# Kernel optimization log

Hardware: AMD Instinct MI355X
Metric: run time of the kernel (lower is better)

## Reference

```python
"""Hybrid diffusion / flow-matching backbone: DEPTH interleaved layers over latent tokens with a context prefix.

Layer i uses token mixer (i mod 2): 0 = multi-scale centred pooling mixer (PoolFormer style),
1 = multi-head latent attention (DeepSeek-V3 style, low-rank q and kv, decoupled 2-D axial rotary key).
Each mixer branch carries a SiLU gate path (Mamba-block style) instead of a separate channel mixer.
Sandwich RMSNorm around every sub-layer, adaLN shift/scale/gate from SiLU(c) (latent) or SiLU(c_ctx) (context).
Context tokens share all layer weights, read only context tokens; latent tokens read context + latent.

Inputs:  x (BATCH, SEQ, D_MODEL), c (BATCH, D_MODEL), ctx (BATCH, CTX_LEN, D_MODEL), c_ctx (D_MODEL,), weights.
Output:  latent stream (BATCH, SEQ, D_MODEL).
"""
import jax, jax.numpy as jnp
from jax import lax

D_MODEL = 2048
BATCH = 8
SEQ = 2048
DEPTH = 2

GRID_W = 64
CTX_LEN = 256
N_MIXERS = 2
N_POOL_LAYERS = (DEPTH + N_MIXERS - 1) // N_MIXERS
N_MLA_LAYERS = DEPTH // N_MIXERS
POOL_WIDTH = D_MODEL
POOL_GROUPS = 4
POOL_GROUP_DIM = POOL_WIDTH // POOL_GROUPS
POOL_WINDOWS = (2, 4, 8, 16)
MLA_HEADS = 16
Q_LORA_RANK = 512
KV_LORA_RANK = 512
QK_NOPE_DIM = 128
QK_ROPE_DIM = 64
V_HEAD_DIM = 128
MLA_WIDTH = MLA_HEADS * V_HEAD_DIM
MLA_IN_WIDTH = Q_LORA_RANK + KV_LORA_RANK + QK_ROPE_DIM + MLA_WIDTH
MLA_SCALE = (QK_NOPE_DIM + QK_ROPE_DIM) ** -0.5
ROPE_BASE = 10000.0
Q_BLOCK = 128
NORM_EPS = 1e-6


def rms_norm(x, g):
    xf = x.astype(jnp.float32)
    y = xf * lax.rsqrt(jnp.mean(xf * xf, axis=-1, keepdims=True) + NORM_EPS)
    return (y * g.astype(jnp.float32)).astype(x.dtype)


def centred_multiscale_pool(u):
    """u (B, L, G, Cg): group g averages over a centred window POOL_WINDOWS[g] (valid positions only),
    via prefix sums, minus the token itself."""
    L = u.shape[1]
    uf = u.astype(jnp.float32)
    cs = jnp.concatenate([jnp.zeros_like(uf[:, :1]), jnp.cumsum(uf, axis=1)], axis=1)
    win = jnp.array(POOL_WINDOWS, dtype=jnp.int32)
    left = win // 2
    right = win - 1 - left
    t = jnp.arange(L, dtype=jnp.int32)[:, None]
    hi = jnp.minimum(t + right + 1, L)
    lo = jnp.maximum(t - left, 0)
    g = jnp.arange(POOL_GROUPS, dtype=jnp.int32)[None, :]
    s = cs[:, hi, g] - cs[:, lo, g]
    mean = s / (hi - lo).astype(jnp.float32)[None, :, :, None]
    return (mean - uf).astype(u.dtype)


def pool_branch(h, w_in, w_grp, b_grp, scale, w_out):
    """h (B, L, D) -> (B, L, D). One sequence (context or latent) pooled on its own."""
    B, L, _ = h.shape
    u, gate = jnp.split(h @ w_in, 2, axis=-1)
    p = centred_multiscale_pool(u.reshape(B, L, POOL_GROUPS, POOL_GROUP_DIM))
    p = jnp.einsum('blgc,gcd->blgd', p, w_grp) + b_grp
    y = p.reshape(B, L, POOL_WIDTH) * scale
    return (y * jax.nn.silu(gate)) @ w_out


def axial_rope_tables(L):
    """2-D axial rotary tables for a flattened grid of ROWS x GRID_W tokens: (L, 2, QK_ROPE_DIM//4)."""
    rows = L // GRID_W
    row = jnp.repeat(jnp.arange(rows, dtype=jnp.float32), GRID_W)
    col = jnp.tile(jnp.arange(GRID_W, dtype=jnp.float32), rows)
    n = QK_ROPE_DIM // 4
    freqs = ROPE_BASE ** (-jnp.arange(n, dtype=jnp.float32) / n)
    ang = jnp.stack([row[:, None] * freqs, col[:, None] * freqs], axis=1)
    return jnp.cos(ang), jnp.sin(ang)


def apply_axial_rope(x, cos, sin):
    """x (..., QK_ROPE_DIM): first half rotated by row angle, second half by column angle."""
    xs = x.reshape(x.shape[:-1] + (2, 2, QK_ROPE_DIM // 4))
    x1, x2 = xs[..., 0, :], xs[..., 1, :]
    cos = cos.astype(x.dtype)
    sin = sin.astype(x.dtype)
    out = jnp.stack([x1 * cos - x2 * sin, x1 * sin + x2 * cos], axis=-2)
    return out.reshape(x.shape)


def mla_project(h, w_in, q_norm, kv_norm, w_uq, w_ukv, rope):
    B, L, _ = h.shape
    proj = h @ w_in
    c_q, c_kv, k_r, gate = jnp.split(
        proj, [Q_LORA_RANK, Q_LORA_RANK + KV_LORA_RANK, Q_LORA_RANK + KV_LORA_RANK + QK_ROPE_DIM], axis=-1)
    q = (rms_norm(c_q, q_norm) @ w_uq).reshape(B, L, MLA_HEADS, QK_NOPE_DIM + QK_ROPE_DIM)
    q_nope, q_rope = q[..., :QK_NOPE_DIM], q[..., QK_NOPE_DIM:]
    kv = (rms_norm(c_kv, kv_norm) @ w_ukv).reshape(B, L, MLA_HEADS, QK_NOPE_DIM + V_HEAD_DIM)
    k_nope, v = kv[..., :QK_NOPE_DIM], kv[..., QK_NOPE_DIM:]
    if rope is not None:
        cos, sin = rope
        q_rope = apply_axial_rope(q_rope, cos[:, None], sin[:, None])
        k_r = apply_axial_rope(k_r, cos, sin)
    return q_nope, q_rope, k_nope, k_r, v, gate


def mla_attend(q_nope, q_rope, k_nope, k_rope, v):
    """q (B, Lq, H, .), k_nope/v (B, Lk, H, .), k_rope (B, Lk, R) -> (B, Lq, H, V)."""
    s = (jnp.einsum('bqhd,bkhd->bhqk', q_nope, k_nope)
         + jnp.einsum('bqhr,bkr->bhqk', q_rope, k_rope)).astype(jnp.float32) * MLA_SCALE
    p = jax.nn.softmax(s, axis=-1).astype(v.dtype)
    return jnp.einsum('bhqk,bkhd->bqhd', p, v)


def blocked_mla_attend(q_nope, q_rope, k_nope, k_rope, v):
    """Sweep Q_BLOCK-query blocks; every block sees all keys. Returns (B, L, H*V)."""
    B, L, H, _ = q_nope.shape
    nb = L // Q_BLOCK
    qn = q_nope.reshape(B, nb, Q_BLOCK, H, QK_NOPE_DIM).transpose(1, 0, 2, 3, 4)
    qr = q_rope.reshape(B, nb, Q_BLOCK, H, QK_ROPE_DIM).transpose(1, 0, 2, 3, 4)
    out = lax.map(lambda qb: mla_attend(qb[0], qb[1], k_nope, k_rope, v), (qn, qr))
    return out.transpose(1, 0, 2, 3, 4).reshape(B, L, H * V_HEAD_DIM)


def mla_branch(h_lat, h_ctx, w_in, q_norm, kv_norm, w_uq, w_ukv, w_out, need_ctx_out):
    L = h_lat.shape[1]
    rope = axial_rope_tables(L)
    qn_l, qr_l, kn_l, kr_l, v_l, g_l = mla_project(h_lat, w_in, q_norm, kv_norm, w_uq, w_ukv, rope)
    qn_c, qr_c, kn_c, kr_c, v_c, g_c = mla_project(h_ctx, w_in, q_norm, kv_norm, w_uq, w_ukv, None)
    kn = jnp.concatenate([kn_c, kn_l], axis=1)
    kr = jnp.concatenate([kr_c, kr_l], axis=1)
    v = jnp.concatenate([v_c, v_l], axis=1)
    o_lat = blocked_mla_attend(qn_l, qr_l, kn, kr, v)
    y_lat = (o_lat * jax.nn.silu(g_l)) @ w_out
    if not need_ctx_out:
        return y_lat, None
    B, Lc = h_ctx.shape[:2]
    o_ctx = mla_attend(qn_c, qr_c, kn_c, kr_c, v_c).reshape(B, Lc, MLA_WIDTH)
    y_ctx = (o_ctx * jax.nn.silu(g_c)) @ w_out
    return y_lat, y_ctx


def setup_inputs(seed: int = 0) -> dict:
    key = jax.random.key(seed)
    ks = jax.random.split(key, 20)
    nrm = jax.random.normal
    f32 = jnp.float32
    return {
        "x": nrm(ks[0], (BATCH, SEQ, D_MODEL), f32),
        "c": nrm(ks[1], (BATCH, D_MODEL), f32),
        "ctx": nrm(ks[2], (BATCH, CTX_LEN, D_MODEL), f32),
        "c_ctx": nrm(ks[3], (D_MODEL,), f32),
        "ada_w": nrm(ks[4], (DEPTH, D_MODEL, 3 * D_MODEL), f32) * D_MODEL ** -0.5,
        "ada_b": nrm(ks[5], (DEPTH, 3 * D_MODEL), f32) * 0.01,
        "pre_norm": 1.0 + 0.1 * nrm(ks[6], (DEPTH, D_MODEL), f32),
        "post_norm": 1.0 + 0.1 * nrm(ks[7], (DEPTH, D_MODEL), f32),
        "pool_w_in": nrm(ks[8], (N_POOL_LAYERS, D_MODEL, 2 * POOL_WIDTH), f32) * D_MODEL ** -0.5,
        "pool_w_grp": nrm(ks[9], (N_POOL_LAYERS, POOL_GROUPS, POOL_GROUP_DIM, POOL_GROUP_DIM), f32) * POOL_GROUP_DIM ** -0.5,
        "pool_b_grp": nrm(ks[10], (N_POOL_LAYERS, POOL_GROUPS, POOL_GROUP_DIM), f32) * 0.01,
        "pool_scale": 1.0 + 0.1 * nrm(ks[11], (N_POOL_LAYERS, POOL_WIDTH), f32),
        "pool_w_out": nrm(ks[12], (N_POOL_LAYERS, POOL_WIDTH, D_MODEL), f32) * POOL_WIDTH ** -0.5,
        "mla_w_in": nrm(ks[13], (N_MLA_LAYERS, D_MODEL, MLA_IN_WIDTH), f32) * D_MODEL ** -0.5,
        "mla_q_norm": 1.0 + 0.1 * nrm(ks[14], (N_MLA_LAYERS, Q_LORA_RANK), f32),
        "mla_kv_norm": 1.0 + 0.1 * nrm(ks[15], (N_MLA_LAYERS, KV_LORA_RANK), f32),
        "mla_w_uq": nrm(ks[16], (N_MLA_LAYERS, Q_LORA_RANK, MLA_HEADS * (QK_NOPE_DIM + QK_ROPE_DIM)), f32) * Q_LORA_RANK ** -0.5,
        "mla_w_ukv": nrm(ks[17], (N_MLA_LAYERS, KV_LORA_RANK, MLA_HEADS * (QK_NOPE_DIM + V_HEAD_DIM)), f32) * KV_LORA_RANK ** -0.5,
        "mla_w_out": nrm(ks[18], (N_MLA_LAYERS, MLA_WIDTH, D_MODEL), f32) * MLA_WIDTH ** -0.5,
    }


def reference(x, c, ctx, c_ctx, ada_w, ada_b, pre_norm, post_norm,
              pool_w_in, pool_w_grp, pool_b_grp, pool_scale, pool_w_out,
              mla_w_in, mla_q_norm, mla_kv_norm, mla_w_uq, mla_w_ukv, mla_w_out):
    for i in range(DEPTH):
        last = i == DEPTH - 1
        j = i // N_MIXERS
        is_pool = (i % N_MIXERS) == 0
        need_ctx_out = not last
        need_ctx_in = need_ctx_out or not is_pool
        shift, scale, gate = jnp.split(jax.nn.silu(c) @ ada_w[i] + ada_b[i], 3, axis=-1)
        h_lat = rms_norm(x, pre_norm[i]) * (1 + scale[:, None]) + shift[:, None]
        h_ctx = None
        gate_c = None
        if need_ctx_in:
            shift_c, scale_c, gate_c = jnp.split(jax.nn.silu(c_ctx) @ ada_w[i] + ada_b[i], 3, axis=-1)
            h_ctx = rms_norm(ctx, pre_norm[i]) * (1 + scale_c) + shift_c
        if is_pool:
            y_lat = pool_branch(h_lat, pool_w_in[j], pool_w_grp[j], pool_b_grp[j], pool_scale[j], pool_w_out[j])
            y_ctx = (pool_branch(h_ctx, pool_w_in[j], pool_w_grp[j], pool_b_grp[j], pool_scale[j], pool_w_out[j])
                     if need_ctx_out else None)
        else:
            y_lat, y_ctx = mla_branch(h_lat, h_ctx, mla_w_in[j], mla_q_norm[j], mla_kv_norm[j],
                                      mla_w_uq[j], mla_w_ukv[j], mla_w_out[j], need_ctx_out)
        x = x + gate[:, None] * rms_norm(y_lat, post_norm[i])
        if need_ctx_out:
            ctx = ctx + gate_c * rms_norm(y_ctx, post_norm[i])
    return x
```

## Files before the change

kernel.hip:

```cpp
#include <hip/hip_runtime.h>
#include <hip/hip_cooperative_groups.h>
#include <hip/hip_bf16.h>
#include <cstdio>
#include <cstdint>
namespace cg = cooperative_groups;

#ifndef MK_N_LAUNCHES
#define MK_N_LAUNCHES 1
#endif

#define LAS __attribute__((address_space(3)))
typedef unsigned short bf16_t;
typedef short bf16x8 __attribute__((ext_vector_type(8)));
typedef short s16x4 __attribute__((ext_vector_type(4)));
typedef float f32x4 __attribute__((ext_vector_type(4)));
typedef float f32x2 __attribute__((ext_vector_type(2)));
typedef float f32x16 __attribute__((ext_vector_type(16)));
typedef unsigned u32x4 __attribute__((ext_vector_type(4)));
typedef unsigned u32x2 __attribute__((ext_vector_type(2)));

constexpr int DM = 2048, NB = 8, SEQ = 2048, CTXL = 256;
constexpr int ML = NB * SEQ, MC = NB * CTXL, MT = ML + MC;
constexpr int NMLA = 3328;
constexpr float EPS = 1e-6f;
constexpr float QSCALE = 0.07216878364870322f * 1.4426950408889634f;

constexpr size_t MiB = 1u << 20;
constexpr size_t WS_MOD = 0;
constexpr size_t WS_SSQ = 512 * 1024;
constexpr size_t WS_BAR = 768 * 1024;
constexpr size_t CTL_ZERO_BYTES = 1 * MiB;
constexpr size_t WS_TAB = 1 * MiB;
constexpr size_t WS_WIN = 2 * MiB, WS_WG = 18 * MiB, WS_WOUT = 20 * MiB, WS_WMLA = 28 * MiB, WS_WUQ = 41 * MiB, WS_WUKV = 44 * MiB, WS_WMO = 48 * MiB;
constexpr size_t WS_H = 64 * MiB, WS_SG = 136 * MiB, WS_Z = 208 * MiB, WS_Y = 280 * MiB, WS_U = 352 * MiB, WS_P = 424 * MiB;
constexpr size_t WS_Q = 352 * MiB, WS_CQ = 448 * MiB, WS_CKV = 466 * MiB, WS_KR = 484 * MiB, WS_KN = WS_H, WS_V = WS_Y;
constexpr size_t WS_END = 496 * MiB;

__device__ __forceinline__ unsigned cvt_pk_bf16(float lo, float hi) { unsigned r; asm volatile("v_cvt_pk_bf16_f32 %0, %1, %2" : "=v"(r) : "v"(lo), "v"(hi)); return r; }
__device__ __forceinline__ float bf_lo(unsigned w) { return __uint_as_float(w << 16); }
__device__ __forceinline__ float bf_hi(unsigned w) { return __uint_as_float(w & 0xffff0000u); }
__device__ __forceinline__ float silu_f(float v) { return v * __builtin_amdgcn_rcpf(1.f + __builtin_amdgcn_exp2f(-1.4426950408889634f * v)); }
__device__ __forceinline__ float wave_sum(float v) {
#pragma unroll
    for (int o = 1; o < 64; o <<= 1) v += __shfl_xor(v, o);
    return v;
}

namespace pg8 {
constexpr int BM = 256, BK = 64, HALF = 128, HTB = HALF * BK * 2, STAGE_BYTES = 8 * HTB, NXCD = 8, WGM = 8;
__host__ __device__ __forceinline__ int lds_byte(int r, int c) { const int st = (r >> 4) * 2 + (c >> 5), rr = r & 15, cc = c & 31, ob = rr * 64 + cc * 2; return st * 1024 + (ob ^ (((ob >> 9) & 1) << 5)); }
__host__ __device__ __forceinline__ void stage_rc(int b, int& R, int& C) { const int st = b / 1024, sb = b % 1024, swz = sb ^ (((sb >> 9) & 1) << 5); R = (st >> 1) * 16 + swz / 64; C = (st & 1) * 32 + (swz % 64) / 2; }
__host__ __device__ __forceinline__ int perm32(int rho) { const int n = rho >> 4, i = rho & 15; return 8 * (i >> 2) + 4 * n + (i & 3); }

struct Unit { int pm, pn; };
struct Gemm { const bf16_t* A; const bf16_t* Bt; int M, N, K, lda, ldb, agrp; };

struct StaticOrder {
    int nM, nN, nwg, G, c;
    __host__ __device__ void init(int M, int N, int G_, int c_) { nM = M / BM; nN = N / BM; nwg = nM * nN; G = G_; c = c_; }
    __host__ __device__ bool next(int i, Unit& u) const {
        const long L = (long)i * G + c; if (L >= nwg) return false;
        int wgid = (int)L; { const int q = nwg / NXCD, r = nwg % NXCD, xcd = wgid % NXCD, off = wgid / NXCD; wgid = (xcd < r ? xcd * (q + 1) : r * (q + 1) + (xcd - r) * q) + off; }
        const int nig = WGM * nN, gid = wgid / nig, fm = gid * WGM, gsz = (nM - fm) < WGM ? (nM - fm) : WGM;
        u.pm = fm + ((wgid % nig) % gsz); u.pn = (wgid % nig) / gsz; return true;
    }
};

template <class Epi>
__device__ __forceinline__ void gemm_phase(LAS unsigned char* lds, const Gemm g, const StaticOrder& S, const Epi& E) {
    const int tid = threadIdx.x, wid = __builtin_amdgcn_readfirstlane(tid >> 6), lane = tid & 63, wr = wid >> 2, wc = wid & 3, fr = lane & 15, fq = lane >> 4;
    const int K = g.K, nt = K / BK;
    unsigned voffA[2], voffB[2];
#pragma unroll
    for (int i = 0; i < 2; ++i) { int R, C; stage_rc(tid * 16 + i * 8192, R, C); const int Rb = Epi::PERM ? ((R & ~31) + perm32(R & 31)) : R;
        voffA[i] = (unsigned)(R * g.lda + C) * 2u; voffB[i] = (unsigned)(Rb * g.ldb + C) * 2u; }
    const size_t kstep = (size_t)(BK * 2);
    const size_t hsA = (size_t)HALF * g.lda * 2, hsB = (size_t)HALF * g.ldb * 2;
    const size_t tsA = 2 * hsA, tsB = 2 * hsB;
    const unsigned ldsw = (unsigned)wid * 1024u;
    const int aoff = lds_byte(wr * 64 + fr, fq * 8), boff = lds_byte(wc * 32 + fr, fq * 8);
#define PG8_SA(b, h) (((b) * 2 + (h)) * HTB)
#define PG8_SB(b, h) ((4 + (b) * 2 + (h)) * HTB)
#define PG8_STAGE(bufoff, gbase, voff) do { _Pragma("unroll") for (int _i = 0; _i < 2; ++_i) \
        __builtin_amdgcn_global_load_lds((const unsigned*)((const char*)(gbase) + (voff)[_i]), (LAS unsigned*)(lds + (bufoff) + ldsw + _i * 8192), 16, 0, 0); } while (0)
#define PG8_LDA(dst, b, h) do { _Pragma("unroll") for (int m = 0; m < 4; ++m) _Pragma("unroll") for (int k = 0; k < 2; ++k) dst[m][k] = *(const LAS bf16x8*)(lds + PG8_SA(b, h) + aoff + m * 2048 + k * 1024); } while (0)
#define PG8_LDB(dst, b, h) do { _Pragma("unroll") for (int n = 0; n < 2; ++n) _Pragma("unroll") for (int k = 0; k < 2; ++k) dst[n][k] = *(const LAS bf16x8*)(lds + PG8_SB(b, h) + boff + n * 2048 + k * 1024); } while (0)
#define PG8_MMA(ai, bj, At, Bt) do { __builtin_amdgcn_s_setprio(1); _Pragma("unroll") for (int m = 0; m < 4; ++m) _Pragma("unroll") for (int n = 0; n < 2; ++n) _Pragma("unroll") for (int k = 0; k < 2; ++k) \
        acc[ai][bj][m][n] = __builtin_amdgcn_mfma_f32_16x16x32_bf16(Bt[n][k], At[m][k], acc[ai][bj][m][n], 0, 0, 0); __builtin_amdgcn_s_setprio(0); } while (0)
#define PG8_WAIT_V(n) asm volatile("s_waitcnt vmcnt(" #n ")" ::: "memory")
#define PG8_WAIT_L(n) asm volatile("s_waitcnt lgkmcnt(" #n ")" ::: "memory")
#define PG8_BAR __builtin_amdgcn_s_barrier()
#define PG8_SCHED __builtin_amdgcn_sched_barrier(0)
#define PG8_AOFF(u) ((g.agrp > 0) ? (size_t)((u).pn / g.agrp) * (size_t)K * 2 : (size_t)0)
    Unit cur, nxt; int ui = 0;
    if (!S.next(0, cur)) return;
    f32x4 acc[2][2][4][2];
#pragma unroll
    for (int a = 0; a < 2; ++a)
#pragma unroll
        for (int b = 0; b < 2; ++b)
#pragma unroll
            for (int m = 0; m < 4; ++m)
#pragma unroll
                for (int n = 0; n < 2; ++n) acc[a][b][m][n] = (f32x4){0.f, 0.f, 0.f, 0.f};
    bf16x8 At[4][2], B0[2][2], B1[2][2];
    const char* cA = (const char*)g.A + (size_t)cur.pm * tsA + PG8_AOFF(cur); const char* cB = (const char*)g.Bt + (size_t)cur.pn * tsB;
    PG8_STAGE(PG8_SB(0, 0), cB, voffB); PG8_STAGE(PG8_SB(0, 1), cB + hsB, voffB); PG8_STAGE(PG8_SA(0, 0), cA, voffA); PG8_STAGE(PG8_SA(0, 1), cA + hsA, voffA);
    if (wr == 1) PG8_BAR;
    PG8_WAIT_V(2); PG8_BAR;
    PG8_STAGE(PG8_SB(1, 0), cB + kstep, voffB); PG8_STAGE(PG8_SA(1, 0), cA + kstep, voffA); PG8_STAGE(PG8_SB(1, 1), cB + hsB + kstep, voffB);
    PG8_WAIT_V(6); PG8_BAR;
    for (;;) {
        const bool has_next = S.next(ui + 1, nxt);
        const char* nA = has_next ? (const char*)g.A + (size_t)nxt.pm * tsA + PG8_AOFF(nxt) : cA; const char* nB = has_next ? (const char*)g.Bt + (size_t)nxt.pn * tsB : cB;
        for (int t = 0; t < nt; t += 2) {
            const bool last = (t == nt - 2);
            const char* a1 = cA + (size_t)(t + 1) * kstep;
            const char* a2 = last ? nA : cA + (size_t)(t + 2) * kstep; const char* b2 = last ? nB : cB + (size_t)(t + 2) * kstep;
            const char* a3 = a2 + kstep; const char* b3 = b2 + kstep;
            PG8_LDB(B0, 0, 0); PG8_LDB(B1, 0, 1); PG8_SCHED; PG8_LDA(At, 0, 0); PG8_STAGE(PG8_SA(1, 1), a1 + hsA, voffA);
            PG8_WAIT_V(8); PG8_WAIT_L(0); PG8_BAR; PG8_MMA(0, 0, At, B0); PG8_MMA(0, 1, At, B1); PG8_BAR; PG8_SCHED;
            PG8_LDA(At, 0, 1); PG8_STAGE(PG8_SB(0, 0), b2, voffB); PG8_STAGE(PG8_SB(0, 1), b2 + hsB, voffB); PG8_STAGE(PG8_SA(0, 0), a2, voffA);
            PG8_WAIT_V(8); PG8_WAIT_L(0); PG8_BAR; PG8_MMA(1, 0, At, B0); PG8_MMA(1, 1, At, B1); PG8_BAR; PG8_SCHED;
            PG8_LDB(B0, 1, 0); PG8_LDB(B1, 1, 1); PG8_SCHED; PG8_LDA(At, 1, 0); PG8_STAGE(PG8_SA(0, 1), a2 + hsA, voffA);
            PG8_WAIT_V(8); PG8_WAIT_L(0); PG8_BAR; PG8_MMA(0, 0, At, B0); PG8_MMA(0, 1, At, B1); PG8_BAR; PG8_SCHED;
            PG8_LDA(At, 1, 1); PG8_STAGE(PG8_SB(1, 0), b3, voffB); PG8_STAGE(PG8_SB(1, 1), b3 + hsB, voffB); PG8_STAGE(PG8_SA(1, 0), a3, voffA);
            PG8_WAIT_V(8); PG8_WAIT_L(0); PG8_BAR; PG8_MMA(1, 0, At, B0); PG8_MMA(1, 1, At, B1); PG8_BAR; PG8_SCHED;
        }
        if (wr == 0) PG8_BAR;
        E(acc, cur, wr, wc, fr, fq);
        if (!has_next) break;
#pragma unroll
        for (int a = 0; a < 2; ++a)
#pragma unroll
            for (int b = 0; b < 2; ++b)
#pragma unroll
                for (int m = 0; m < 4; ++m)
#pragma unroll
                    for (int n = 0; n < 2; ++n) acc[a][b][m][n] = (f32x4){0.f, 0.f, 0.f, 0.f};
        cur = nxt; cA = nA; cB = nB; ++ui;
        if (wr == 1) PG8_BAR;
    }
    PG8_WAIT_V(0);
    PG8_BAR;
#undef PG8_SA
#undef PG8_SB
#undef PG8_STAGE
#undef PG8_LDA
#undef PG8_LDB
#undef PG8_MMA
#undef PG8_WAIT_V
#undef PG8_WAIT_L
#undef PG8_BAR
#undef PG8_SCHED
#undef PG8_AOFF
}

__device__ __forceinline__ u32x4 pack8(f32x4 v0, f32x4 v1) { u32x4 w; w.x = cvt_pk_bf16(v0[0], v0[1]); w.y = cvt_pk_bf16(v0[2], v0[3]); w.z = cvt_pk_bf16(v1[0], v1[1]); w.w = cvt_pk_bf16(v1[2], v1[3]); return w; }
__device__ __forceinline__ f32x4 silu4(f32x4 v) { return (f32x4){silu_f(v[0]), silu_f(v[1]), silu_f(v[2]), silu_f(v[3])}; }

struct EpiPlain {
    static constexpr bool PERM = true;
    bf16_t* O; int ldc;
    __device__ __forceinline__ void operator()(const f32x4 (&acc)[2][2][4][2], const Unit& u, int wr, int wc, int fr, int fq) const {
        const int row0 = u.pm * BM + wr * 64 + fr, col0 = u.pn * BM + wc * 32 + 8 * fq;
#pragma unroll
        for (int ai = 0; ai < 2; ++ai)
#pragma unroll
            for (int m = 0; m < 4; ++m) { bf16_t* rowp = O + (size_t)(row0 + ai * HALF + m * 16) * ldc + col0;
#pragma unroll
                for (int bj = 0; bj < 2; ++bj) *(u32x4*)(rowp + bj * HALF) = pack8(acc[ai][bj][m][0], acc[ai][bj][m][1]); }
    }
};
struct EpiPoolIn {
    static constexpr bool PERM = true;
    bf16_t* U; bf16_t* SG;
    __device__ __forceinline__ void operator()(const f32x4 (&acc)[2][2][4][2], const Unit& u, int wr, int wc, int fr, int fq) const {
        const int t = u.pn >> 3; bf16_t* base = t ? SG : U;
        const int row0 = u.pm * BM + wr * 64 + fr, col0 = (u.pn & 7) * BM + wc * 32 + 8 * fq;
#pragma unroll
        for (int ai = 0; ai < 2; ++ai)
#pragma unroll
            for (int m = 0; m < 4; ++m) { bf16_t* rowp = base + (size_t)(row0 + ai * HALF + m * 16) * DM + col0;
#pragma unroll
                for (int bj = 0; bj < 2; ++bj) { f32x4 v0 = acc[ai][bj][m][0], v1 = acc[ai][bj][m][1];
                    if (t) { v0 = silu4(v0); v1 = silu4(v1); }
                    *(u32x4*)(rowp + bj * HALF) = pack8(v0, v1); } }
    }
};
struct EpiGrp {
    static constexpr bool PERM = true;
    const bf16_t* SG; bf16_t* Z; const float* bias; const float* scale;
    __device__ __forceinline__ void operator()(const f32x4 (&acc)[2][2][4][2], const Unit& u, int wr, int wc, int fr, int fq) const {
        const int row0 = u.pm * BM + wr * 64 + fr, col0 = u.pn * BM + wc * 32 + 8 * fq;
        f32x4 bv[2][2], sv[2][2];
#pragma unroll
        for (int bj = 0; bj < 2; ++bj)
#pragma unroll
            for (int n = 0; n < 2; ++n) { bv[bj][n] = *(const f32x4*)(bias + col0 + bj * HALF + 4 * n); sv[bj][n] = *(const f32x4*)(scale + col0 + bj * HALF + 4 * n); }
#pragma unroll
        for (int ai = 0; ai < 2; ++ai)
#pragma unroll
            for (int m = 0; m < 4; ++m) { const size_t off = (size_t)(row0 + ai * HALF + m * 16) * DM + col0;
#pragma unroll
                for (int bj = 0; bj < 2; ++bj) { const u32x4 gw = *(const u32x4*)(SG + off + bj * HALF);
                    f32x4 v0 = (acc[ai][bj][m][0] + bv[bj][0]) * sv[bj][0], v1 = (acc[ai][bj][m][1] + bv[bj][1]) * sv[bj][1];
                    v0 = v0 * (f32x4){bf_lo(gw.x), bf_hi(gw.x), bf_lo(gw.y), bf_hi(gw.y)}; v1 = v1 * (f32x4){bf_lo(gw.z), bf_hi(gw.z), bf_lo(gw.w), bf_hi(gw.w)};
                    *(u32x4*)(Z + off + bj * HALF) = pack8(v0, v1); } }
    }
};
struct EpiMlaIn {
    static constexpr bool PERM = true;
    bf16_t *CQ, *CKV, *KR, *SG; float* ssq; const f32x2* tab;
    __device__ __forceinline__ void operator()(const f32x4 (&acc)[2][2][4][2], const Unit& u, int wr, int wc, int fr, int fq) const {
        const int pn = u.pn, row0 = u.pm * BM + wr * 64 + fr;
        if (pn < 4) {
            bf16_t* base = pn < 2 ? CQ : CKV; float* ss = ssq + (pn < 2 ? 0 : MT);
            const int col0 = (pn & 1) * BM + wc * 32 + 8 * fq;
#pragma unroll
            for (int ai = 0; ai < 2; ++ai)
#pragma unroll
                for (int m = 0; m < 4; ++m) { const int row = row0 + ai * HALF + m * 16; bf16_t* rowp = base + (size_t)row * 512 + col0; float s = 0.f;
#pragma unroll
                    for (int bj = 0; bj < 2; ++bj) { const f32x4 v0 = acc[ai][bj][m][0], v1 = acc[ai][bj][m][1];
                        s += (v0[0] * v0[0] + v0[1] * v0[1]) + (v0[2] * v0[2] + v0[3] * v0[3]) + (v1[0] * v1[0] + v1[1] * v1[1]) + (v1[2] * v1[2] + v1[3] * v1[3]);
                        *(u32x4*)(rowp + bj * HALF) = pack8(v0, v1); }
                    s += __shfl_xor(s, 16); s += __shfl_xor(s, 32);
                    if (fq == 0) atomicAdd(ss + row, s); }
        } else if (pn < 12) {
            if (u.pm < ML / BM) {
                const int col0 = (pn - 4) * BM + wc * 32 + 8 * fq;
#pragma unroll
                for (int ai = 0; ai < 2; ++ai)
#pragma unroll
                    for (int m = 0; m < 4; ++m) { bf16_t* rowp = SG + (size_t)(row0 + ai * HALF + m * 16) * DM + col0;
#pragma unroll
                        for (int bj = 0; bj < 2; ++bj) *(u32x4*)(rowp + bj * HALF) = pack8(silu4(acc[ai][bj][m][0]), silu4(acc[ai][bj][m][1])); }
            }
        } else {
            if (wc < 2) {
                const bool lat = u.pm < ML / BM;
#pragma unroll
                for (int ai = 0; ai < 2; ++ai)
#pragma unroll
                    for (int m = 0; m < 4; ++m) { const int row = row0 + ai * HALF + m * 16;
                        f32x4 v0 = acc[ai][0][m][0], v1 = acc[ai][0][m][1];
                        if (lat) {
                            const int t = row & (SEQ - 1), pos = wc == 0 ? (t >> 6) : (t & 63);
                            const f32x2* tp = tab + pos * 16 + 8 * (fq & 1);
                            f32x4 p0, p1;
#pragma unroll
                            for (int j = 0; j < 4; ++j) { p0[j] = __shfl_xor(v0[j], 32); p1[j] = __shfl_xor(v1[j], 32); }
                            const bool first = fq < 2;
#pragma unroll
                            for (int j = 0; j < 4; ++j) { const f32x2 c0 = tp[j], c1 = tp[4 + j];
                                v0[j] = first ? (v0[j] * c0.x - p0[j] * c0.y) : (p0[j] * c0.y + v0[j] * c0.x);
                                v1[j] = first ? (v1[j] * c1.x - p1[j] * c1.y) : (p1[j] * c1.y + v1[j] * c1.x); }
                        }
                        *(u32x4*)(KR + (size_t)row * 64 + wc * 32 + 8 * fq) = pack8(v0, v1); }
            }
        }
    }
};
struct EpiQ {
    static constexpr bool PERM = false;
    bf16_t* Q; const float* ssq; const f32x2* tab;
    __device__ __forceinline__ void operator()(const f32x4 (&acc)[2][2][4][2], const Unit& u, int wr, int wc, int fr, int fq) const {
        const int row0 = u.pm * BM + wr * 64 + fr;
#pragma unroll
        for (int ai = 0; ai < 2; ++ai)
#pragma unroll
            for (int m = 0; m < 4; ++m) { const int row = row0 + ai * HALF + m * 16; const float rs = __builtin_amdgcn_rsqf(ssq[row] * (1.f / 512.f) + EPS) * QSCALE; const int t = row & (SEQ - 1);
#pragma unroll
                for (int bj = 0; bj < 2; ++bj) { const int gcol = u.pn * 8 + bj * 4 + wc, hg = gcol % 6;
                    f32x4 x1 = acc[ai][bj][m][0] * rs, x2 = acc[ai][bj][m][1] * rs;
                    if (hg >= 4) { const int pos = hg == 4 ? (t >> 6) : (t & 63); const f32x2* tp = tab + pos * 16 + 4 * fq;
#pragma unroll
                        for (int j = 0; j < 4; ++j) { const f32x2 cs = tp[j]; const float a = x1[j], b = x2[j]; x1[j] = a * cs.x - b * cs.y; x2[j] = a * cs.y + b * cs.x; } }
                    bf16_t* p = Q + (size_t)row * 3072 + gcol * 32 + 4 * fq;
                    u32x2 w0, w1; w0.x = cvt_pk_bf16(x1[0], x1[1]); w0.y = cvt_pk_bf16(x1[2], x1[3]); w1.x = cvt_pk_bf16(x2[0], x2[1]); w1.y = cvt_pk_bf16(x2[2], x2[3]);
                    *(u32x2*)p = w0; *(u32x2*)(p + 16) = w1; } }
    }
};
struct EpiKV {
    static constexpr bool PERM = true;
    bf16_t* KN; bf16_t* V; const float* ssq;
    __device__ __forceinline__ void operator()(const f32x4 (&acc)[2][2][4][2], const Unit& u, int wr, int wc, int fr, int fq) const {
        const int row0 = u.pm * BM + wr * 64 + fr, col0 = u.pn * 128 + wc * 32 + 8 * fq;
#pragma unroll
        for (int ai = 0; ai < 2; ++ai)
#pragma unroll
            for (int m = 0; m < 4; ++m) { const int row = row0 + ai * HALF + m * 16; const float rs = __builtin_amdgcn_rsqf(ssq[row] * (1.f / 512.f) + EPS);
                *(u32x4*)(KN + (size_t)row * DM + col0) = pack8(acc[ai][0][m][0] * rs, acc[ai][0][m][1] * rs);
                *(u32x4*)(V + (size_t)row * DM + col0) = pack8(acc[ai][1][m][0] * rs, acc[ai][1][m][1] * rs); }
    }
};
}

namespace att {
constexpr int NW = 8, QBLK = 32, KVBLK = 64, NT = (CTXL + SEQ) / KVBLK;
constexpr int SHM_V = KVBLK * 128 * 2, SHM_K = KVBLK * 192 * 2;
#ifndef ATT_NQREG
#define ATT_NQREG 12
#endif
constexpr int NQREG = ATT_NQREG, SHM_QR = (12 - NQREG) * 8192, SHM_ATTN = 3 * SHM_V + 3 * SHM_K + NW * 64 * 4 + SHM_QR + NW * 4096;
constexpr float THRL = 8.f * 1.4426950408889634f;
#define KSWZ(row, colB) ((row) * 384 + ((colB) ^ (((row) & 7) << 4)))
#define SBAR() __builtin_amdgcn_sched_barrier(0)
__device__ __forceinline__ int crow(int r, int hi) { return (r & 3) + 8 * (r >> 2) + 4 * hi; }
__device__ __forceinline__ void partialSM(f32x16& p0, f32x16& p1, float& m_reg, float& mn, float& alpha) {
  float pmax = p0[0];
#pragma unroll
  for (int r = 1; r < 16; ++r) pmax = fmaxf(pmax, p0[r]);
#pragma unroll
  for (int r = 0; r < 16; ++r) pmax = fmaxf(pmax, p1[r]);
  { auto rr = __builtin_amdgcn_permlane32_swap(__float_as_uint(pmax), __float_as_uint(pmax), false, false);
    pmax = fmaxf(__uint_as_float(rr[0]), __uint_as_float(rr[1])); }
  if (__builtin_expect(__all(pmax - m_reg <= THRL), 1)) { mn = m_reg; alpha = 1.f; }
  else { mn = fmaxf(m_reg, pmax); alpha = __builtin_amdgcn_exp2f(m_reg - mn); m_reg = mn; }
#pragma unroll
  for (int r = 0; r < 16; ++r) p0[r] = p0[r] - mn;
#pragma unroll
  for (int r = 0; r < 16; ++r) p1[r] = p1[r] - mn;
#pragma unroll
  for (int r = 0; r < 16; ++r) p0[r] = __builtin_amdgcn_exp2f(p0[r]);
}
__device__ __forceinline__ void finishSM(f32x16& p0, f32x16& p1, float alpha, float& l_reg, bf16x8& pa0, bf16x8& pa1, bf16x8& pa2, bf16x8& pa3) {
#pragma unroll
  for (int r = 0; r < 16; ++r) p1[r] = __builtin_amdgcn_exp2f(p1[r]);
  float ps = 0;
#pragma unroll
  for (int r = 0; r < 16; ++r) ps += p0[r];
#pragma unroll
  for (int r = 0; r < 16; ++r) ps += p1[r];
  { auto rr = __builtin_amdgcn_permlane32_swap(__float_as_uint(ps), __float_as_uint(ps), false, false);
    ps = __uint_as_float(rr[0]) + __uint_as_float(rr[1]); }
  l_reg = l_reg * alpha + ps;
#define PK4(P, BASE, OUT) do { unsigned a0 = cvt_pk_bf16(P[BASE + 0], P[BASE + 1]), a1 = cvt_pk_bf16(P[BASE + 2], P[BASE + 3]);   \
    unsigned b0 = cvt_pk_bf16(P[BASE + 4], P[BASE + 5]), b1 = cvt_pk_bf16(P[BASE + 6], P[BASE + 7]);                              \
    auto r0 = __builtin_amdgcn_permlane32_swap(a0, b0, false, false); auto r1 = __builtin_amdgcn_permlane32_swap(a1, b1, false, false); \
    u32x4 w = {r0[0], r1[0], r0[1], r1[1]}; OUT = *reinterpret_cast<bf16x8*>(&w); } while (0)
  PK4(p0, 0, pa0); PK4(p0, 8, pa1); PK4(p1, 0, pa2); PK4(p1, 8, pa3);
#undef PK4
}
__device__ __forceinline__ void qkt(f32x16& p0, f32x16& p1, const char* Ks, const bf16x8* qr, const char* Qr, int kbase) {
  p0 = f32x16{}; p1 = f32x16{};
  const char* kb = Ks + kbase;
  bf16x8 k0[3], k1[3];
#define KLD(d) do { k0[(d) % 3] = *reinterpret_cast<const bf16x8*>(kb + (d) * 512); k1[(d) % 3] = *reinterpret_cast<const bf16x8*>(kb + 12288 + (d) * 512); } while (0)
  KLD(0); KLD(1);
#pragma unroll
  for (int d0 = 0; d0 < 12; ++d0) {
    if (d0 + 2 < 12) KLD(d0 + 2);
    const bf16x8 qf = d0 < NQREG ? qr[d0 < NQREG ? d0 : 0] : *reinterpret_cast<const bf16x8*>(Qr + (d0 - NQREG) * 8192);
    p0 = __builtin_amdgcn_mfma_f32_32x32x16_bf16(k0[d0 % 3], qf, p0, 0, 0, 0);
    p1 = __builtin_amdgcn_mfma_f32_32x32x16_bf16(k1[d0 % 3], qf, p1, 0, 0, 0);
    SBAR(); }
#undef KLD
}
__device__ __forceinline__ int v_st(int k, int c) { const int kk = (k & ~0xC) | ((k & 4) << 1) | ((k & 8) >> 1); return ((kk >> 3) * 4 + (c >> 5)) * 512 + ((kk & 7) * 32 + (c & 31)) * 2; }
__device__ __forceinline__ int v_rd_base(int lane) { return ((lane & 3) << 3) | (((lane >> 2) & 3) << 6) | (((lane >> 4) & 1) << 5) | (((lane >> 5) & 1) << 8); }
constexpr int v_rd_off(int d0, int ks, int half) { return d0 * 512 + ks * 4096 + half * 2048; }
template <int OFF> __device__ __forceinline__ s16x4 tr_read(int vb) {
  s16x4 r; asm volatile("ds_read_b64_tr_b16 %0, %1 offset:%2" : "=&v"(r) : "v"(vb), "i"(OFF) : "memory"); return r;
}
struct VFrag { s16x4 l0, h0, l1, h1, l2, h2, l3, h3; };
template <int D0> __device__ __forceinline__ void v_read8(VFrag& f, int vb) {
  f.l0 = tr_read<v_rd_off(D0, 0, 0)>(vb); f.h0 = tr_read<v_rd_off(D0, 0, 1)>(vb); f.l1 = tr_read<v_rd_off(D0, 1, 0)>(vb); f.h1 = tr_read<v_rd_off(D0, 1, 1)>(vb);
  f.l2 = tr_read<v_rd_off(D0, 2, 0)>(vb); f.h2 = tr_read<v_rd_off(D0, 2, 1)>(vb); f.l3 = tr_read<v_rd_off(D0, 3, 0)>(vb); f.h3 = tr_read<v_rd_off(D0, 3, 1)>(vb);
}
__device__ __forceinline__ void pv_mma(f32x16& od, const VFrag& f, bf16x8 pa0, bf16x8 pa1, bf16x8 pa2, bf16x8 pa3) {
#define PK(L, H) (bf16x8){L[0], L[1], L[2], L[3], H[0], H[1], H[2], H[3]}
  od = __builtin_amdgcn_mfma_f32_32x32x16_bf16(pa0, PK(f.l0, f.h0), od, 0, 0, 0);
  od = __builtin_amdgcn_mfma_f32_32x32x16_bf16(pa1, PK(f.l1, f.h1), od, 0, 0, 0);
  od = __builtin_amdgcn_mfma_f32_32x32x16_bf16(pa2, PK(f.l2, f.h2), od, 0, 0, 0);
  od = __builtin_amdgcn_mfma_f32_32x32x16_bf16(pa3, PK(f.l3, f.h3), od, 0, 0, 0);
#undef PK
}
__device__ __forceinline__ void pv_d0(f32x16* o, int vb, bf16x8 pa0, bf16x8 pa1, bf16x8 pa2, bf16x8 pa3) {
  VFrag fa, fb;
  v_read8<0>(fa, vb); v_read8<1>(fb, vb);
  asm volatile("s_waitcnt lgkmcnt(8)" ::: "memory"); SBAR(); pv_mma(o[0], fa, pa0, pa1, pa2, pa3); SBAR();
  v_read8<2>(fa, vb);
  asm volatile("s_waitcnt lgkmcnt(8)" ::: "memory"); SBAR(); pv_mma(o[1], fb, pa0, pa1, pa2, pa3); SBAR();
  v_read8<3>(fb, vb);
  asm volatile("s_waitcnt lgkmcnt(8)" ::: "memory"); SBAR(); pv_mma(o[2], fa, pa0, pa1, pa2, pa3); SBAR();
  asm volatile("s_waitcnt lgkmcnt(0)" ::: "memory"); SBAR(); pv_mma(o[3], fb, pa0, pa1, pa2, pa3); SBAR();
}
constexpr int SLOT_K = SHM_K, SLOT_V = SHM_V, RING_BYTES = 3 * (SLOT_K + SLOT_V);
constexpr int NUNITS = NB * 16 * (SEQ / 256);
__device__ __forceinline__ void attn_phase(const bf16_t* __restrict__ Q, const bf16_t* __restrict__ KN, const bf16_t* __restrict__ KR, const bf16_t* __restrict__ V,
                                           const bf16_t* __restrict__ SG, bf16_t* __restrict__ Z, int vcu, int G, char* lds, LAS unsigned char* ldsl) {
  const int tid = threadIdx.x, wid = __builtin_amdgcn_readfirstlane(tid >> 6), lane = tid & 63, r32 = lane & 31, hi = lane >> 5;
  char* K_lds = lds; char* V_lds = lds + 3 * SLOT_K;
  float* wsf = (float*)(lds + RING_BYTES) + wid * 64; float* li_l = wsf; float* al_l = wsf + 32;
  char* Qr = lds + RING_BYTES + NW * 64 * 4 + tid * 16;
  const int vb0 = (int)(uintptr_t)V_lds + v_rd_base(lane);
  const int kbase = ((r32 >> 4) * 384 + (r32 & 15)) * 16 + hi * 256;
  int kofs[3], vofs[2]; bool krope[3];
#pragma unroll
  for (int i = 0; i < 3; ++i) { const int p = 3 * wid + i, row = (p / 6) * 16 + (lane & 15), chunk = 4 * (p % 6) + (lane >> 4);
    krope[i] = chunk >= 16; kofs[i] = krope[i] ? row * 128 + (chunk - 16) * 16 : row * 4096 + chunk * 16; }
#pragma unroll
  for (int i = 0; i < 2; ++i) { const int B = (2 * wid + i) * 1024 + lane * 16, sub = B >> 9, within = (B & 511) >> 1, kk = (sub >> 2) * 8 + (within >> 5);
    const int k = (kk & ~0xC) | ((kk & 4) << 1) | ((kk & 8) >> 1), c = (sub & 3) * 32 + (within & 31); vofs[i] = k * 4096 + c * 2; }
#define KROW(j, b_) ((j) < 4 ? ML + (b_) * CTXL + (j) * KVBLK : (b_) * SEQ + ((j) - 4) * KVBLK)
#define DMA_TILE(j, b_, h_, slot) do { const int rb_ = KROW(j, b_); \
    const char* kn_ = (const char*)KN + (size_t)rb_ * 4096 + (h_) * 256; const char* kr_ = (const char*)KR + (size_t)rb_ * 128; const char* v_ = (const char*)V + (size_t)rb_ * 4096 + (h_) * 256; \
    _Pragma("unroll") for (int i_ = 0; i_ < 3; ++i_) __builtin_amdgcn_global_load_lds((const unsigned*)((krope[i_] ? kr_ : kn_) + kofs[i_]), (LAS unsigned*)(ldsl + (slot) * SLOT_K + (3 * wid + i_) * 1024), 16, 0, 0); \
    _Pragma("unroll") for (int i_ = 0; i_ < 2; ++i_) __builtin_amdgcn_global_load_lds((const unsigned*)(v_ + vofs[i_]), (LAS unsigned*)(ldsl + 3 * SLOT_K + (slot) * SLOT_V + (2 * wid + i_) * 1024), 16, 0, 0); } while (0)
#define TILE_SYNC() do { asm volatile("s_waitcnt vmcnt(0)" ::: "memory"); __syncthreads(); } while (0)
#define RESC(a) do { if (__any((a) < 1.f)) { if (hi == 0) al_l[r32] = (a); asm volatile("s_waitcnt lgkmcnt(0)" ::: "memory"); \
    _Pragma("unroll") for (int d = 0; d < 4; ++d) _Pragma("unroll") for (int r = 0; r < 16; ++r) o[d][r] *= al_l[crow(r, hi)]; } } while (0)
  const int half = wid >> 2;
  const int nun_wg = vcu < NUNITS ? (NUNITS - 1 - vcu) / G + 1 : 0, T = nun_wg * NT;
#define ABAR() do { asm volatile("s_waitcnt lgkmcnt(0)" ::: "memory"); __builtin_amdgcn_s_barrier(); asm volatile("" ::: "memory"); } while (0)
#define VWAIT() asm volatile("s_waitcnt vmcnt(0)" ::: "memory")
#define DMA_T(t_) do { const int ui_ = (t_) / NT, j_ = (t_) - ui_ * NT, un_ = vcu + ui_ * G; DMA_TILE(j_, (un_ >> 7), ((un_ >> 3) & 15), ((t_) % 3)); } while (0)
#define LOADQ(un_) do { const int qb_ = (un_) & 7, h_ = ((un_) >> 3) & 15, b_ = (un_) >> 7; const bf16_t* Qw = Q + (size_t)(b_ * SEQ + qb_ * 256 + wid * QBLK + r32) * 3072 + h_ * 192 + hi * 8; \
    _Pragma("unroll") for (int d0 = 0; d0 < NQREG; ++d0) qr[d0] = *reinterpret_cast<const bf16x8*>(Qw + d0 * 16); \
    _Pragma("unroll") for (int d0 = NQREG; d0 < 12; ++d0) *reinterpret_cast<bf16x8*>(Qr + (d0 - NQREG) * 8192) = *reinterpret_cast<const bf16x8*>(Qw + d0 * 16); } while (0)
#define EPILOGUE(un_) do { const int qb_ = (un_) & 7, h_ = ((un_) >> 3) & 15, b_ = (un_) >> 7; \
    if (hi == 0) li_l[r32] = l_reg; asm volatile("s_waitcnt lgkmcnt(0)" ::: "memory"); \
    const size_t ob = (size_t)(b_ * SEQ + qb_ * 256 + wid * QBLK + (lane >> 3)) * DM + h_ * 128 + (lane & 7) * 8; \
    _Pragma("unroll") for (int hf = 0; hf < 2; ++hf) { \
      _Pragma("unroll") for (int r = 0; r < 16; ++r) { const float rl = __builtin_amdgcn_rcpf(li_l[crow(r, hi)]); \
        _Pragma("unroll") for (int dd = 0; dd < 2; ++dd) epi[crow(r, hi) * 64 + dd * 32 + r32] = (bf16_t)(cvt_pk_bf16(o[hf * 2 + dd][r] * rl, 0.f) & 0xffffu); } \
      asm volatile("s_waitcnt lgkmcnt(0)" ::: "memory"); \
      _Pragma("unroll") for (int i4 = 0; i4 < 4; ++i4) { const u32x4 ov = *(const u32x4*)(epi + (i4 * 8 + (lane >> 3)) * 64 + (lane & 7) * 8); \
        const size_t gi = ob + (size_t)(i4 * 8) * DM + hf * 64; const u32x4 gv = *(const u32x4*)(SG + gi); u32x4 zv; \
        zv.x = cvt_pk_bf16(bf_lo(ov.x) * bf_lo(gv.x), bf_hi(ov.x) * bf_hi(gv.x)); zv.y = cvt_pk_bf16(bf_lo(ov.y) * bf_lo(gv.y), bf_hi(ov.y) * bf_hi(gv.y)); \
        zv.z = cvt_pk_bf16(bf_lo(ov.z) * bf_lo(gv.z), bf_hi(ov.z) * bf_hi(gv.z)); zv.w = cvt_pk_bf16(bf_lo(ov.w) * bf_lo(gv.w), bf_hi(ov.w) * bf_hi(gv.w)); \
        *(u32x4*)(Z + gi) = zv; } \
      asm volatile("s_waitcnt lgkmcnt(0)" ::: "memory"); } } while (0)
  bf16_t* epi = (bf16_t*)(lds + RING_BYTES + NW * 64 * 4 + SHM_QR + wid * 4096);
  if (T > 0) {
    float m_reg = -1e30f, l_reg = 0, mn, al; f32x16 o[4] = {}; bf16x8 qr[NQREG]; f32x16 p0, p1; bf16x8 pa0, pa1, pa2, pa3;
    DMA_T(0); DMA_T(1);
    LOADQ(vcu);
    VWAIT(); __syncthreads();
    if (half == 1) ABAR();
    int slot = 0, pslot = 2, t = 0;
#define SEG_S() do { if (half == 1 && t + 2 < T) DMA_T(t + 2); \
      partialSM(p0, p1, m_reg, mn, al); RESC(al); finishSM(p0, p1, al, l_reg, pa0, pa1, pa2, pa3); \
      if (half == 0) VWAIT(); SBAR(); ABAR(); pslot = slot; slot = slot == 2 ? 0 : slot + 1; ++t; } while (0)
    for (int ui = 0; ui < nun_wg; ++ui) {
      SBAR();
      if (half == 0 && t >= 1 && t + 1 < T) DMA_T(t + 1);
      if (ui > 0) {
        pv_d0(o, vb0 + pslot * SLOT_V, pa0, pa1, pa2, pa3);
        EPILOGUE(vcu + (ui - 1) * G);
        m_reg = -1e30f; l_reg = 0;
#pragma unroll
        for (int d = 0; d < 4; ++d) o[d] = f32x16{};
        LOADQ(vcu + ui * G);
      }
      qkt(p0, p1, K_lds + slot * SLOT_K, qr, Qr, kbase);
      if (half == 1) VWAIT();
      SBAR(); ABAR();
      SEG_S();
      for (int j = 1; j < NT; ++j) {
        SBAR();
        if (half == 0 && t + 1 < T) DMA_T(t + 1);
        qkt(p0, p1, K_lds + slot * SLOT_K, qr, Qr, kbase); SBAR();
        pv_d0(o, vb0 + pslot * SLOT_V, pa0, pa1, pa2, pa3);
        if (half == 1) VWAIT();
        SBAR(); ABAR();
        SEG_S();
      }
    }
#undef SEG_S
    pv_d0(o, vb0 + pslot * SLOT_V, pa0, pa1, pa2, pa3);
    EPILOGUE(vcu + (nun_wg - 1) * G);
    if (half == 0) ABAR();
  }
  asm volatile("s_waitcnt vmcnt(0)" ::: "memory"); __syncthreads();
#undef ABAR
#undef VWAIT
#undef DMA_T
#undef LOADQ
#undef EPILOGUE
#undef KROW
#undef DMA_TILE
#undef TILE_SYNC
#undef RESC
}
}


#define XB_TMO      128
#define XB_XCNT(j)  (256  + 64 * (j))
#define XB_XSUB(j)  (1280 + 64 * (j))
#define XB_XGEN(j)  (2304 + 64 * (j))
#define XB_TOP      3328
#define XB_TOPGEN   3392
#define XCD_BAR_WORDS 3456
#define XB_SPIN_CAP (1u << 22)
__device__ __forceinline__ unsigned xb_ld(unsigned* p)              { return __hip_atomic_load(p, __ATOMIC_RELAXED, __HIP_MEMORY_SCOPE_AGENT); }
__device__ __forceinline__ unsigned xb_add(unsigned* p, unsigned v) { return __hip_atomic_fetch_add(p, v, __ATOMIC_RELAXED, __HIP_MEMORY_SCOPE_AGENT); }
__device__ __forceinline__ unsigned xb_xcc_id() { return (unsigned)__builtin_amdgcn_s_getreg((3 << 11) | 20) & 0xFu; }
#define XB_SPIN(cond, bar) do { unsigned _sp = 0; while (cond) { __builtin_amdgcn_s_sleep(1); \
    if ((++_sp & 255u) == 0u) { if (xb_ld(&(bar)[XB_TMO])) break; if (_sp > XB_SPIN_CAP) { atomicAdd(&(bar)[XB_TMO], 1u); break; } } } } while (0)
struct XcdBarrier { unsigned* bar; unsigned x; volatile LAS unsigned* st; };
__device__ __forceinline__ XcdBarrier xcd_barrier_post(unsigned* bar, volatile LAS unsigned* st) {
    XcdBarrier b; b.bar = bar; b.x = xb_xcc_id(); b.st = st;
    if (threadIdx.x == 0) (void)xb_add(&bar[XB_XCNT(b.x)], 1u);
    return b;
}
__device__ __forceinline__ void xcd_barrier_complete(unsigned* bar, unsigned x, unsigned& nloc, unsigned& nx) {
    const unsigned G = gridDim.x;
    unsigned sum, cnt, mine, sp = 0u;
    for (;;) {
        sum = 0u; cnt = 0u; mine = 0u;
#pragma unroll
        for (unsigned j = 0; j < 16; ++j) { const unsigned c = xb_ld(&bar[XB_XCNT(j)]); sum += c; cnt += (c > 0u) ? 1u : 0u; mine = (j == x) ? c : mine; }
        if (sum == G) break;
        __builtin_amdgcn_s_sleep(1);
        if ((++sp & 255u) == 0u) { if (xb_ld(&bar[XB_TMO])) break; if (sp > XB_SPIN_CAP) { atomicAdd(&bar[XB_TMO], 1u); break; } }
    }
    nloc = mine > 0u ? mine : 1u; nx = cnt > 0u ? cnt : 1u;
}
__device__ __forceinline__ void xcd_barrier(const XcdBarrier& b) {
    asm volatile("s_waitcnt vmcnt(0)" ::: "memory");
    __syncthreads();
    if (threadIdx.x == 0) {
        unsigned* bar = b.bar;
        __builtin_amdgcn_s_waitcnt(0);
        unsigned nloc = b.st[0], nx = b.st[1];
        if (nloc == 0u) { xcd_barrier_complete(bar, b.x, nloc, nx); b.st[0] = nloc; b.st[1] = nx; }
        const unsigned old = xb_add(&bar[XB_XSUB(b.x)], 1u);
        const unsigned gen = old / nloc;
        if (old + 1u == (gen + 1u) * nloc) {
            __builtin_amdgcn_fence(__ATOMIC_RELEASE, "agent");
            asm volatile("s_waitcnt vmcnt(0)" ::: "memory");
            const unsigned og = xb_add(&bar[XB_TOP], 1u);
            const unsigned tg = og / nx;
            if (og + 1u == (tg + 1u) * nx) xb_add(&bar[XB_TOPGEN], 1u);
            else XB_SPIN(xb_ld(&bar[XB_TOPGEN]) == tg, bar);
            __builtin_amdgcn_fence(__ATOMIC_ACQUIRE, "agent");
            xb_add(&bar[XB_XGEN(b.x)], 1u);
            asm volatile("s_waitcnt vmcnt(0)" ::: "memory");
        } else {
            XB_SPIN(xb_ld(&bar[XB_XGEN(b.x)]) == gen, bar);
            __builtin_amdgcn_fence(__ATOMIC_ACQUIRE, "agent");
            asm volatile("s_waitcnt vmcnt(0)" ::: "memory");
        }
    }
    __syncthreads();
}
constexpr int NWAVES = 8;
constexpr int LDS_BYTES = 163840;
constexpr int N_PHASES = 12;
constexpr int MISC_OFF = 163840 - 256; static_assert(att::SHM_ATTN <= MISC_OFF, "LDS map");

struct Args { const float* in[19]; float* out; unsigned char* ws; int ph_lo, ph_hi; };

struct Frame {
    LAS unsigned char* lds;
    int tid, lane, wave, gw, NGW, G;
    unsigned char* ws;
};

__device__ __forceinline__ void tr_item(const float* W, int K, int N, bf16_t* WT, const float* gk, LAS float* scr, int item, int lane, bool mla_reorder = false) {
    const int nblk = N / 32, kb = item / nblk, nb = item % nblk, k0 = 64 * kb, n0 = 32 * nb;
    const int d0 = mla_reorder ? (nb < 32 ? n0 : (nb < 34 ? n0 + 2048 : n0 - 64)) : n0;
    f32x4 wv[8];
#pragma unroll
    for (int i = 0; i < 8; ++i) wv[i] = *(const f32x4*)(W + (size_t)(k0 + 8 * i + (lane >> 3)) * N + n0 + (lane & 7) * 4);
#pragma unroll
    for (int i = 0; i < 8; ++i) { const int kk = 8 * i + (lane >> 3); f32x4 v = wv[i]; if (gk) v = v * gk[k0 + kk];
        LAS float* d = scr + kk * 33 + (lane & 7) * 4; d[0] = v[0]; d[1] = v[1]; d[2] = v[2]; d[3] = v[3]; }
    asm volatile("s_waitcnt lgkmcnt(0)" ::: "memory");
    const int c = lane & 7;
#pragma unroll
    for (int j = 0; j < 4; ++j) { const int n = (lane >> 3) + 8 * j; const LAS float* s = scr + (8 * c) * 33 + n;
        u32x4 o; o.x = cvt_pk_bf16(s[0 * 33], s[1 * 33]); o.y = cvt_pk_bf16(s[2 * 33], s[3 * 33]); o.z = cvt_pk_bf16(s[4 * 33], s[5 * 33]); o.w = cvt_pk_bf16(s[6 * 33], s[7 * 33]);
        *(u32x4*)(WT + (size_t)(d0 + n) * K + k0 + 8 * c) = o; }
    asm volatile("s_waitcnt lgkmcnt(0)" ::: "memory");
}

__device__ __forceinline__ void gemv_item(const float* c, const float* c_ctx, const float* ada_w, const float* ada_b, float* mod, int it, int lane) {
    const int l = it / 768, rem = it % 768, kc = rem / 24, cgp = rem % 24, k0 = kc * 64;
    float s[9];
#pragma unroll
    for (int r = 0; r < 8; ++r) s[r] = silu_f(c[r * DM + k0 + lane]);
    s[8] = silu_f(c_ctx[k0 + lane]);
    const float* W = ada_w + (size_t)l * DM * 6144 + (size_t)k0 * 6144 + cgp * 256 + lane * 4;
    f32x4 acc[9];
#pragma unroll
    for (int r = 0; r < 9; ++r) acc[r] = (f32x4){0.f, 0.f, 0.f, 0.f};
#pragma unroll 16
    for (int kk = 0; kk < 64; ++kk) { const f32x4 w = *(const f32x4*)(W + (size_t)kk * 6144);
#pragma unroll
        for (int r = 0; r < 9; ++r) { const float sk = __uint_as_float(__builtin_amdgcn_readlane(__float_as_uint(s[r]), kk)); acc[r] += w * sk; } }
    const int col = cgp * 256 + lane * 4;
    f32x4 bv = (f32x4){0.f, 0.f, 0.f, 0.f};
    if (kc == 0) bv = *(const f32x4*)(ada_b + l * 6144 + col);
#pragma unroll
    for (int r = 0; r < 9; ++r) { float* m = mod + (size_t)(l * 9 + r) * 6144 + col;
#pragma unroll
        for (int j = 0; j < 4; ++j) atomicAdd(m + j, acc[r][j] + bv[j]); }
}

__device__ __forceinline__ void load_row_f32(const float* p, int lane, f32x4 (&v)[8]) {
#pragma unroll
    for (int j = 0; j < 8; ++j) v[j] = *(const f32x4*)(p + 4 * lane + 256 * j);
}
__device__ __forceinline__ float sumsq8(const f32x4 (&v)[8]) {
    float s = 0.f;
#pragma unroll
    for (int j = 0; j < 8; ++j) s += (v[j][0] * v[j][0] + v[j][1] * v[j][1]) + (v[j][2] * v[j][2] + v[j][3] * v[j][3]);
    return wave_sum(s);
}
__device__ __forceinline__ void modulate_store(const f32x4 (&v)[8], float rstd, const float* pn, const float* modr, bf16_t* orow, int lane) {
#pragma unroll
    for (int j = 0; j < 8; ++j) { const int col = 4 * lane + 256 * j;
        const f32x4 g = *(const f32x4*)(pn + col), sh = *(const f32x4*)(modr + col), sc = *(const f32x4*)(modr + DM + col);
        const f32x4 hh = v[j] * rstd * g * (sc + 1.f) + sh;
        u32x2 w; w.x = cvt_pk_bf16(hh[0], hh[1]); w.y = cvt_pk_bf16(hh[2], hh[3]);
        *(u32x2*)(orow + col) = w; }
}


template <int WIN> __device__ __forceinline__ void pool_chunk(const bf16_t* Ub, bf16_t* Pb, int t0, int L) {
    constexpr int LEFT = WIN / 2, RIGHT = WIN - 1 - LEFT, NR = 8 + WIN - 1;
    u32x4 rw[NR];
#pragma unroll
    for (int k = 0; k < NR; ++k) { const int t = t0 - LEFT + k; rw[k] = (t >= 0 && t < L) ? *(const u32x4*)(Ub + (size_t)t * DM) : (u32x4){0u, 0u, 0u, 0u}; }
    float S8[8];
#pragma unroll
    for (int e = 0; e < 8; ++e) S8[e] = 0.f;
#define ACC8(q_, sgn) do { const u32x4 a_ = (q_); S8[0] += sgn bf_lo(a_.x); S8[1] += sgn bf_hi(a_.x); S8[2] += sgn bf_lo(a_.y); S8[3] += sgn bf_hi(a_.y); \
                          S8[4] += sgn bf_lo(a_.z); S8[5] += sgn bf_hi(a_.z); S8[6] += sgn bf_lo(a_.w); S8[7] += sgn bf_hi(a_.w); } while (0)
#pragma unroll
    for (int k = 0; k < WIN; ++k) ACC8(rw[k], +);
#pragma unroll
    for (int i = 0; i < 8; ++i) { const int t = t0 + i; const int lo_ = t - LEFT < 0 ? 0 : t - LEFT, hi_ = t + RIGHT + 1 > L ? L : t + RIGHT + 1;
        const float inv = 1.f / (float)(hi_ - lo_); const u32x4 w = rw[i + LEFT];
        u32x4 o; o.x = cvt_pk_bf16(S8[0] * inv - bf_lo(w.x), S8[1] * inv - bf_hi(w.x)); o.y = cvt_pk_bf16(S8[2] * inv - bf_lo(w.y), S8[3] * inv - bf_hi(w.y));
        o.z = cvt_pk_bf16(S8[4] * inv - bf_lo(w.z), S8[5] * inv - bf_hi(w.z)); o.w = cvt_pk_bf16(S8[6] * inv - bf_lo(w.w), S8[7] * inv - bf_hi(w.w));
        *(u32x4*)(Pb + (size_t)t * DM) = o;
        if (i < 7) { ACC8(rw[i + WIN], +); ACC8(rw[i], -); } }
#undef ACC8
}

__global__ void __launch_bounds__(NWAVES * 64, 2) mk_fwd(Args args) {
    extern __shared__ __attribute__((aligned(16))) unsigned char lds[];
    cg::grid_group grid = cg::this_grid();
    Frame F;
    F.lds = (LAS unsigned char*)lds;
    F.tid = threadIdx.x; F.lane = F.tid & 63; F.wave = __builtin_amdgcn_readfirstlane(F.tid >> 6);
    F.G = gridDim.x; F.gw = blockIdx.x * NWAVES + F.wave; F.NGW = F.G * NWAVES; F.ws = args.ws;
    unsigned char* ws = args.ws;
    const int lo = args.ph_lo, hi = args.ph_hi;
#ifndef PHASE_MASK
#define PHASE_MASK 0xFFF
#endif
#define IN(k) (((PHASE_MASK >> (k)) & 1) && lo <= (k) && (k) < hi)
#ifndef DBL_MASK
#define DBL_MASK 0
#endif

#define SEAM(k) do { if (IN(k) && IN((k) + 1)) { if ((k) == 0) grid.sync(); else xcd_barrier(bar); } } while (0)
    volatile LAS unsigned* MISC = (volatile LAS unsigned*)(F.lds + MISC_OFF);
    if (F.tid < 16) MISC[F.tid] = 0u;
    __syncthreads();
    XcdBarrier bar; bar.bar = (unsigned*)(args.ws + WS_BAR); bar.x = 0; bar.st = MISC;
    if (hi - lo > 1) bar = xcd_barrier_post((unsigned*)(args.ws + WS_BAR), MISC);
    const float* x = args.in[0]; const float* c = args.in[1]; const float* ctx = args.in[2]; const float* c_ctx = args.in[3];
    const float* ada_w = args.in[4]; const float* ada_b = args.in[5]; const float* pre_norm = args.in[6]; const float* post_norm = args.in[7];
    float* mod = (float*)(ws + WS_MOD); float* ssq = (float*)(ws + WS_SSQ); f32x2* tab = (f32x2*)(ws + WS_TAB);
    bf16_t* WIN = (bf16_t*)(ws + WS_WIN); bf16_t* WG = (bf16_t*)(ws + WS_WG); bf16_t* WOUT = (bf16_t*)(ws + WS_WOUT); bf16_t* WMLA = (bf16_t*)(ws + WS_WMLA);
    bf16_t* WUQ = (bf16_t*)(ws + WS_WUQ); bf16_t* WUKV = (bf16_t*)(ws + WS_WUKV); bf16_t* WMO = (bf16_t*)(ws + WS_WMO);
    bf16_t* H = (bf16_t*)(ws + WS_H); bf16_t* SG = (bf16_t*)(ws + WS_SG); bf16_t* Z = (bf16_t*)(ws + WS_Z); bf16_t* Y = (bf16_t*)(ws + WS_Y);
    bf16_t* U = (bf16_t*)(ws + WS_U); bf16_t* P = (bf16_t*)(ws + WS_P); bf16_t* Q = (bf16_t*)(ws + WS_Q); bf16_t* CQ = (bf16_t*)(ws + WS_CQ);
    bf16_t* CKV = (bf16_t*)(ws + WS_CKV); bf16_t* KR = (bf16_t*)(ws + WS_KR); bf16_t* KN = (bf16_t*)(ws + WS_KN); bf16_t* V = (bf16_t*)(ws + WS_V);
    const int NTHR = F.G * NWAVES * 64;
#define FRESH() int gtid; do { int t_ = threadIdx.x; asm volatile("" : "+v"(t_)); F.tid = t_; F.lane = t_ & 63; gtid = blockIdx.x * (NWAVES * 64) + t_; (void)gtid; } while (0)

    if (IN(0)) { FRESH();
        LAS float* scr = (LAS float*)(F.lds + F.wave * 16384);
        constexpr int I_GEMV = 2 * 32 * 24;
        constexpr int I_WIN = 32 * 128, I_WG = 4 * 8 * 16, I_WOUT = 32 * 64, I_WMLA = 32 * 98, I_WUQ = 8 * 96, I_WUKV = 8 * 128, I_WMO = 32 * 64;
        constexpr int NITEMS = I_GEMV + I_WIN + I_WG + I_WOUT + I_WMLA + I_WUQ + I_WUKV + I_WMO;
        for (int it = F.gw; it < NITEMS; it += F.NGW) {
            int r = it;
            if (r < I_GEMV) { gemv_item(c, c_ctx, ada_w, ada_b, mod, r, F.lane); continue; } r -= I_GEMV;
            if (r < I_WIN) { tr_item(args.in[8], DM, 4096, WIN, nullptr, scr, r, F.lane); continue; } r -= I_WIN;
            if (r < I_WG) { const int g = r / 128; tr_item(args.in[9] + (size_t)g * 512 * 512, 512, 512, WG + (size_t)g * 512 * 512, nullptr, scr, r % 128, F.lane); continue; } r -= I_WG;
            if (r < I_WOUT) { tr_item(args.in[12], DM, DM, WOUT, nullptr, scr, r, F.lane); continue; } r -= I_WOUT;
            if (r < I_WMLA) { tr_item(args.in[13], DM, 3136, WMLA, nullptr, scr, r, F.lane, true); continue; } r -= I_WMLA;
            if (r < I_WUQ) { tr_item(args.in[16], 512, 3072, WUQ, args.in[14], scr, r, F.lane); continue; } r -= I_WUQ;
            if (r < I_WUKV) { tr_item(args.in[17], 512, 4096, WUKV, args.in[15], scr, r, F.lane); continue; } r -= I_WUKV;
            tr_item(args.in[18], DM, DM, WMO, nullptr, scr, r, F.lane);
        }
        for (int i = gtid; i < (NMLA - 3136) * DM / 8; i += NTHR) *(u32x4*)(WMLA + (size_t)3136 * DM + (size_t)i * 8) = (u32x4){0u, 0u, 0u, 0u};
        if (gtid < 1024) { const int pos = gtid >> 4, i = gtid & 15; const float fr = powf(10000.f, -(float)i / 16.f); const float ang = (float)pos * fr; float sn, cs; sincosf(ang, &sn, &cs); tab[gtid] = (f32x2){cs, sn}; }
    }
    SEAM(0);
    if (IN(1)) { FRESH();
        for (int row0 = F.gw * 3; row0 < MT; row0 += F.NGW * 3) {
            f32x4 v[3][8];
#pragma unroll
            for (int q = 0; q < 3; ++q) { const int row = row0 + q; const float* src = row < ML ? x + (size_t)row * DM : ctx + (size_t)(row - ML) * DM; load_row_f32(src, F.lane, v[q]); }
#pragma unroll
            for (int q = 0; q < 3; ++q) { const int row = row0 + q; const int r = row < ML ? row / SEQ : 8;
                const float rstd = __builtin_amdgcn_rsqf(sumsq8(v[q]) * (1.f / DM) + EPS);
                modulate_store(v[q], rstd, pre_norm, mod + (size_t)r * 6144, H + (size_t)row * DM, F.lane); }
        }
    }
    SEAM(1);
    if (IN(2)) {
        pg8::Gemm g{H, WIN, MT, 4096, DM, DM, DM, 0}; pg8::StaticOrder S; S.init(MT, 4096, F.G, (int)blockIdx.x);
        pg8::EpiPoolIn E{U, SG};
        pg8::gemm_phase<pg8::EpiPoolIn>(F.lds, g, S, E);
    }
    SEAM(2);
    if (IN(3)) { FRESH();
        for (int item = gtid; item < (MT / 8) * 256; item += NTHR) {
            const int cc = item & 255, row0 = (item >> 8) * 8;
            int base, L; if (row0 < ML) { base = row0 & ~(SEQ - 1); L = SEQ; } else { base = ML + ((row0 - ML) & ~(CTXL - 1)); L = CTXL; }
            const int t0 = row0 - base, gidx = cc >> 6;
            const bf16_t* Ub = U + (size_t)base * DM + cc * 8; bf16_t* Pb = P + (size_t)base * DM + cc * 8;
            switch (gidx) {
                case 0: pool_chunk<2>(Ub, Pb, t0, L); break;
                case 1: pool_chunk<4>(Ub, Pb, t0, L); break;
                case 2: pool_chunk<8>(Ub, Pb, t0, L); break;
                default: pool_chunk<16>(Ub, Pb, t0, L); break;
            }
        }
    }
    SEAM(3);
    if (IN(4)) {
        pg8::Gemm g{P, WG, MT, DM, 512, DM, 512, 2}; pg8::StaticOrder S; S.init(MT, DM, F.G, (int)blockIdx.x);
        pg8::EpiGrp E{SG, Z, args.in[10], args.in[11]};
        pg8::gemm_phase<pg8::EpiGrp>(F.lds, g, S, E);
    }
    SEAM(4);
    if (IN(5)) {
        pg8::Gemm g{Z, WOUT, MT, DM, DM, DM, DM, 0}; pg8::StaticOrder S; S.init(MT, DM, F.G, (int)blockIdx.x);
        pg8::EpiPlain E{Y, DM};
        pg8::gemm_phase<pg8::EpiPlain>(F.lds, g, S, E);
    }
    SEAM(5);
    if (IN(6)) { FRESH();
        for (int row0 = F.gw * 3; row0 < MT; row0 += F.NGW * 3) {
            f32x4 v[3][8]; u32x2 yw[3][8];
#pragma unroll
            for (int q = 0; q < 3; ++q) { const int row = row0 + q; const float* src = row < ML ? x + (size_t)row * DM : ctx + (size_t)(row - ML) * DM; load_row_f32(src, F.lane, v[q]);
                const bf16_t* yr = Y + (size_t)row * DM;
#pragma unroll
                for (int j = 0; j < 8; ++j) yw[q][j] = *(const u32x2*)(yr + 4 * F.lane + 256 * j); }
#pragma unroll
            for (int q = 0; q < 3; ++q) { const int row = row0 + q; const bool lat = row < ML; const int r = lat ? row / SEQ : 8;
                float sy = 0.f;
#pragma unroll
                for (int j = 0; j < 8; ++j) { const float a = bf_lo(yw[q][j].x), b = bf_hi(yw[q][j].x), c2 = bf_lo(yw[q][j].y), d = bf_hi(yw[q][j].y); sy += (a * a + b * b) + (c2 * c2 + d * d); }
                const float rsy = __builtin_amdgcn_rsqf(wave_sum(sy) * (1.f / DM) + EPS);
                const float* m0 = mod + (size_t)r * 6144;
#pragma unroll
                for (int j = 0; j < 8; ++j) { const int col = 4 * F.lane + 256 * j; const f32x4 gt = *(const f32x4*)(m0 + 2 * DM + col), pn = *(const f32x4*)(post_norm + col);
                    const f32x4 y4 = (f32x4){bf_lo(yw[q][j].x), bf_hi(yw[q][j].x), bf_lo(yw[q][j].y), bf_hi(yw[q][j].y)};
                    v[q][j] = v[q][j] + gt * (y4 * rsy * pn);
                    if (lat) *(f32x4*)(args.out + (size_t)row * DM + col) = v[q][j]; }
                const float rstd = __builtin_amdgcn_rsqf(sumsq8(v[q]) * (1.f / DM) + EPS);
                modulate_store(v[q], rstd, pre_norm + DM, mod + (size_t)(9 + r) * 6144, H + (size_t)row * DM, F.lane); }
        }
    }
    SEAM(6);
    if (IN(7)) {
        pg8::Gemm g{H, WMLA, MT, NMLA, DM, DM, DM, 0}; pg8::StaticOrder S; S.init(MT, NMLA, F.G, (int)blockIdx.x);
        pg8::EpiMlaIn E{CQ, CKV, KR, SG, ssq, tab};
        pg8::gemm_phase<pg8::EpiMlaIn>(F.lds, g, S, E);
    }
    SEAM(7);
    if (IN(8)) {
        { pg8::Gemm g{CQ, WUQ, ML, 3072, 512, 512, 512, 0}; pg8::StaticOrder S; S.init(ML, 3072, F.G, (int)blockIdx.x);
          pg8::EpiQ E{Q, ssq, tab};
          pg8::gemm_phase<pg8::EpiQ>(F.lds, g, S, E); }
        { pg8::Gemm g{CKV, WUKV, MT, 4096, 512, 512, 512, 0}; pg8::StaticOrder S; S.init(MT, 4096, F.G, (int)blockIdx.x);
          pg8::EpiKV E{KN, V, ssq + MT};
          pg8::gemm_phase<pg8::EpiKV>(F.lds, g, S, E); }
    }
    SEAM(8);
    if (IN(9)) {
        const int bx = blockIdx.x, vcu = (F.G % 8 == 0) ? (bx % 8) * (F.G / 8) + bx / 8 : bx;
        att::attn_phase(Q, KN, KR, V, SG, Z, vcu, F.G, (char*)lds, F.lds);
    }
    SEAM(9);
    if (IN(10)) {
        pg8::Gemm g{Z, WMO, ML, DM, DM, DM, DM, 0}; pg8::StaticOrder S; S.init(ML, DM, F.G, (int)blockIdx.x);
        pg8::EpiPlain E{Y, DM};
        pg8::gemm_phase<pg8::EpiPlain>(F.lds, g, S, E);
    }
    SEAM(10);
    if (IN(11)) { FRESH();
        for (int row0 = F.gw * 2; row0 < ML; row0 += F.NGW * 2) {
            f32x4 v[2][8]; u32x2 yw[2][8];
#pragma unroll
            for (int q = 0; q < 2; ++q) { const int row = row0 + q; load_row_f32(args.out + (size_t)row * DM, F.lane, v[q]);
                const bf16_t* yr = Y + (size_t)row * DM;
#pragma unroll
                for (int j = 0; j < 8; ++j) yw[q][j] = *(const u32x2*)(yr + 4 * F.lane + 256 * j); }
#pragma unroll
            for (int q = 0; q < 2; ++q) { const int row = row0 + q; const int r = row / SEQ;
                float sy = 0.f;
#pragma unroll
                for (int j = 0; j < 8; ++j) { const float a = bf_lo(yw[q][j].x), b = bf_hi(yw[q][j].x), c2 = bf_lo(yw[q][j].y), d = bf_hi(yw[q][j].y); sy += (a * a + b * b) + (c2 * c2 + d * d); }
                const float rsy = __builtin_amdgcn_rsqf(wave_sum(sy) * (1.f / DM) + EPS);
                const float* m1 = mod + (size_t)(9 + r) * 6144;
#pragma unroll
                for (int j = 0; j < 8; ++j) { const int col = 4 * F.lane + 256 * j; const f32x4 gt = *(const f32x4*)(m1 + 2 * DM + col), pn = *(const f32x4*)(post_norm + DM + col);
                    const f32x4 y4 = (f32x4){bf_lo(yw[q][j].x), bf_hi(yw[q][j].x), bf_lo(yw[q][j].y), bf_hi(yw[q][j].y)};
                    *(f32x4*)(args.out + (size_t)row * DM + col) = v[q][j] + gt * (y4 * rsy * pn); }
            }
        }
    }
#undef IN
#undef SEAM
}

extern "C" void kernel_launch(void* const* d_in, const int* in_sizes, int n_in, void* d_out, int out_size, void* d_ws, size_t ws_size, hipStream_t stream) {
    static int grid = 0;
    if (grid == 0) {
        if (n_in != 19 || out_size != ML * DM || ws_size < WS_END) { fprintf(stderr, "kernel_launch: unexpected shapes (n_in %d out %d ws %zu)\n", n_in, out_size, ws_size); grid = -1; return; }
        int dev = 0, cus = 0, per_cu = 0;
        hipGetDevice(&dev); hipDeviceGetAttribute(&cus, hipDeviceAttributeMultiprocessorCount, dev);
        if (hipFuncSetAttribute((const void*)mk_fwd, hipFuncAttributeMaxDynamicSharedMemorySize, LDS_BYTES) != hipSuccess) { fprintf(stderr, "kernel_launch: hipFuncSetAttribute failed\n"); grid = -1; return; }
        hipOccupancyMaxActiveBlocksPerMultiprocessor(&per_cu, (const void*)mk_fwd, NWAVES * 64, LDS_BYTES);
        (void)hipGetLastError();
        if (per_cu < 1) per_cu = 1;
        grid = cus * 1;
        (void)per_cu;
    }
    if (grid < 0) return;
    hipMemsetAsync((char*)d_ws, 0, CTL_ZERO_BYTES, stream);
    Args a{};
    for (int i = 0; i < 19; ++i) a.in[i] = (const float*)d_in[i];
    a.out = (float*)d_out; a.ws = (unsigned char*)d_ws;
#if MK_N_LAUNCHES == 1
    a.ph_lo = 0; a.ph_hi = N_PHASES;
    void* kargs[] = {&a};
    hipError_t e = hipLaunchCooperativeKernel((const void*)mk_fwd, dim3(grid), dim3(NWAVES * 64), kargs, LDS_BYTES, stream);
    if (e != hipSuccess) fprintf(stderr, "cooperative launch failed: %s (grid %d)\n", hipGetErrorString(e), grid);
#else
    for (int p = 0; p < N_PHASES; ++p) for (int rep = 0; rep < (((DBL_MASK >> p) & 1) ? 2 : 1); ++rep) { a.ph_lo = p; a.ph_hi = p + 1; hipLaunchKernelGGL(mk_fwd, dim3(grid), dim3(NWAVES * 64), LDS_BYTES, stream, a); }
#endif
}
```

Baseline: 1.797 ms.

## Defer MLA weight prep into idle GEMM tails and split K/V attention DMA

Moves the MLA and output-projection weight transposes and part of the adaLN GEMV out of the initial prep phase. They now run on blocks left idle in the tails of the pool GEMM phases, and the transpose loop is software-pipelined. The grid-wide sync at seam 0 becomes an XCD barrier plus an optional grid sync, which relies on each block's data dependencies staying local. Separately, the Q epilogue now uses a permuted layout with shuffle-based rotary and 16-byte stores, and attention splits K and V DMA across the two wave halves. The QK^T loop also gets deeper K prefetch and raised wave priority.

```diff
diff --git a/kernel.hip b/kernel.hip
--- a/kernel.hip
+++ b/kernel.hip
@@ -263,23 +263,26 @@
     }
 };
 struct EpiQ {
-    static constexpr bool PERM = false;
+    static constexpr bool PERM = true;
     bf16_t* Q; const float* ssq; const f32x2* tab;
     __device__ __forceinline__ void operator()(const f32x4 (&acc)[2][2][4][2], const Unit& u, int wr, int wc, int fr, int fq) const {
-        const int row0 = u.pm * BM + wr * 64 + fr;
+        const int row0 = u.pm * BM + wr * 64 + fr; const bool first = fq < 2;
 #pragma unroll
         for (int ai = 0; ai < 2; ++ai)
 #pragma unroll
             for (int m = 0; m < 4; ++m) { const int row = row0 + ai * HALF + m * 16; const float rs = __builtin_amdgcn_rsqf(ssq[row] * (1.f / 512.f) + EPS) * QSCALE; const int t = row & (SEQ - 1);
 #pragma unroll
                 for (int bj = 0; bj < 2; ++bj) { const int gcol = u.pn * 8 + bj * 4 + wc, hg = gcol % 6;
-                    f32x4 x1 = acc[ai][bj][m][0] * rs, x2 = acc[ai][bj][m][1] * rs;
-                    if (hg >= 4) { const int pos = hg == 4 ? (t >> 6) : (t & 63); const f32x2* tp = tab + pos * 16 + 4 * fq;
-#pragma unroll
-                        for (int j = 0; j < 4; ++j) { const f32x2 cs = tp[j]; const float a = x1[j], b = x2[j]; x1[j] = a * cs.x - b * cs.y; x2[j] = a * cs.y + b * cs.x; } }
-                    bf16_t* p = Q + (size_t)row * 3072 + gcol * 32 + 4 * fq;
-                    u32x2 w0, w1; w0.x = cvt_pk_bf16(x1[0], x1[1]); w0.y = cvt_pk_bf16(x1[2], x1[3]); w1.x = cvt_pk_bf16(x2[0], x2[1]); w1.y = cvt_pk_bf16(x2[2], x2[3]);
-                    *(u32x2*)p = w0; *(u32x2*)(p + 16) = w1; } }
+                    f32x4 v0 = acc[ai][bj][m][0] * rs, v1 = acc[ai][bj][m][1] * rs;
+                    if (hg >= 4) { const int pos = hg == 4 ? (t >> 6) : (t & 63); const f32x2* tp = tab + pos * 16 + 8 * (fq & 1);
+                        f32x4 p0, p1;
+#pragma unroll
+                        for (int j = 0; j < 4; ++j) { p0[j] = __shfl_xor(v0[j], 32); p1[j] = __shfl_xor(v1[j], 32); }
+#pragma unroll
+                        for (int j = 0; j < 4; ++j) { const f32x2 c0 = tp[j], c1 = tp[4 + j];
+                            v0[j] = first ? (v0[j] * c0.x - p0[j] * c0.y) : (p0[j] * c0.y + v0[j] * c0.x);
+                            v1[j] = first ? (v1[j] * c1.x - p1[j] * c1.y) : (p1[j] * c1.y + v1[j] * c1.x); } }
+                    *(u32x4*)(Q + (size_t)row * 3072 + gcol * 32 + 8 * fq) = pack8(v0, v1); } }
     }
 };
 struct EpiKV {
@@ -346,16 +349,18 @@
 __device__ __forceinline__ void qkt(f32x16& p0, f32x16& p1, const char* Ks, const bf16x8* qr, const char* Qr, int kbase) {
   p0 = f32x16{}; p1 = f32x16{};
   const char* kb = Ks + kbase;
-  bf16x8 k0[3], k1[3];
-#define KLD(d) do { k0[(d) % 3] = *reinterpret_cast<const bf16x8*>(kb + (d) * 512); k1[(d) % 3] = *reinterpret_cast<const bf16x8*>(kb + 12288 + (d) * 512); } while (0)
-  KLD(0); KLD(1);
+  bf16x8 k0[4], k1[4];
+#define KLD(d) do { k0[(d) % 4] = *reinterpret_cast<const bf16x8*>(kb + (d) * 512); k1[(d) % 4] = *reinterpret_cast<const bf16x8*>(kb + 12288 + (d) * 512); } while (0)
+  KLD(0); KLD(1); KLD(2);
+  __builtin_amdgcn_s_setprio(1);
 #pragma unroll
   for (int d0 = 0; d0 < 12; ++d0) {
-    if (d0 + 2 < 12) KLD(d0 + 2);
+    if (d0 + 3 < 12) KLD(d0 + 3);
     const bf16x8 qf = d0 < NQREG ? qr[d0 < NQREG ? d0 : 0] : *reinterpret_cast<const bf16x8*>(Qr + (d0 - NQREG) * 8192);
-    p0 = __builtin_amdgcn_mfma_f32_32x32x16_bf16(k0[d0 % 3], qf, p0, 0, 0, 0);
-    p1 = __builtin_amdgcn_mfma_f32_32x32x16_bf16(k1[d0 % 3], qf, p1, 0, 0, 0);
+    p0 = __builtin_amdgcn_mfma_f32_32x32x16_bf16(k0[d0 % 4], qf, p0, 0, 0, 0);
+    p1 = __builtin_amdgcn_mfma_f32_32x32x16_bf16(k1[d0 % 4], qf, p1, 0, 0, 0);
     SBAR(); }
+  __builtin_amdgcn_s_setprio(0);
 #undef KLD
 }
 __device__ __forceinline__ int v_st(int k, int c) { const int kk = (k & ~0xC) | ((k & 4) << 1) | ((k & 8) >> 1); return ((kk >> 3) * 4 + (c >> 5)) * 512 + ((kk & 7) * 32 + (c & 31)) * 2; }
@@ -397,18 +402,20 @@
   char* Qr = lds + RING_BYTES + NW * 64 * 4 + tid * 16;
   const int vb0 = (int)(uintptr_t)V_lds + v_rd_base(lane);
   const int kbase = ((r32 >> 4) * 384 + (r32 & 15)) * 16 + hi * 256;
-  int kofs[3], vofs[2]; bool krope[3];
-#pragma unroll
-  for (int i = 0; i < 3; ++i) { const int p = 3 * wid + i, row = (p / 6) * 16 + (lane & 15), chunk = 4 * (p % 6) + (lane >> 4);
+  int kofs[6], vofs[4]; bool krope[6];
+  const int wq = wid & 3;
+#pragma unroll
+  for (int i = 0; i < 6; ++i) { const int p = 6 * wq + i, row = (p / 6) * 16 + (lane & 15), chunk = 4 * (p % 6) + (lane >> 4);
     krope[i] = chunk >= 16; kofs[i] = krope[i] ? row * 128 + (chunk - 16) * 16 : row * 4096 + chunk * 16; }
 #pragma unroll
-  for (int i = 0; i < 2; ++i) { const int B = (2 * wid + i) * 1024 + lane * 16, sub = B >> 9, within = (B & 511) >> 1, kk = (sub >> 2) * 8 + (within >> 5);
+  for (int i = 0; i < 4; ++i) { const int B = (4 * wq + i) * 1024 + lane * 16, sub = B >> 9, within = (B & 511) >> 1, kk = (sub >> 2) * 8 + (within >> 5);
     const int k = (kk & ~0xC) | ((kk & 4) << 1) | ((kk & 8) >> 1), c = (sub & 3) * 32 + (within & 31); vofs[i] = k * 4096 + c * 2; }
 #define KROW(j, b_) ((j) < 4 ? ML + (b_) * CTXL + (j) * KVBLK : (b_) * SEQ + ((j) - 4) * KVBLK)
-#define DMA_TILE(j, b_, h_, slot) do { const int rb_ = KROW(j, b_); \
-    const char* kn_ = (const char*)KN + (size_t)rb_ * 4096 + (h_) * 256; const char* kr_ = (const char*)KR + (size_t)rb_ * 128; const char* v_ = (const char*)V + (size_t)rb_ * 4096 + (h_) * 256; \
-    _Pragma("unroll") for (int i_ = 0; i_ < 3; ++i_) __builtin_amdgcn_global_load_lds((const unsigned*)((krope[i_] ? kr_ : kn_) + kofs[i_]), (LAS unsigned*)(ldsl + (slot) * SLOT_K + (3 * wid + i_) * 1024), 16, 0, 0); \
-    _Pragma("unroll") for (int i_ = 0; i_ < 2; ++i_) __builtin_amdgcn_global_load_lds((const unsigned*)(v_ + vofs[i_]), (LAS unsigned*)(ldsl + 3 * SLOT_K + (slot) * SLOT_V + (2 * wid + i_) * 1024), 16, 0, 0); } while (0)
+#define DMA_K(j, b_, h_, slot) do { const int rb_ = KROW(j, b_); \
+    const char* kn_ = (const char*)KN + (size_t)rb_ * 4096 + (h_) * 256; const char* kr_ = (const char*)KR + (size_t)rb_ * 128; \
+    _Pragma("unroll") for (int i_ = 0; i_ < 6; ++i_) __builtin_amdgcn_global_load_lds((const unsigned*)((krope[i_] ? kr_ : kn_) + kofs[i_]), (LAS unsigned*)(ldsl + (slot) * SLOT_K + (6 * wq + i_) * 1024), 16, 0, 0); } while (0)
+#define DMA_V(j, b_, h_, slot) do { const int rb_ = KROW(j, b_); const char* v_ = (const char*)V + (size_t)rb_ * 4096 + (h_) * 256; \
+    _Pragma("unroll") for (int i_ = 0; i_ < 4; ++i_) __builtin_amdgcn_global_load_lds((const unsigned*)(v_ + vofs[i_]), (LAS unsigned*)(ldsl + 3 * SLOT_K + (slot) * SLOT_V + (4 * wq + i_) * 1024), 16, 0, 0); } while (0)
 #define TILE_SYNC() do { asm volatile("s_waitcnt vmcnt(0)" ::: "memory"); __syncthreads(); } while (0)
 #define RESC(a) do { if (__any((a) < 1.f)) { if (hi == 0) al_l[r32] = (a); asm volatile("s_waitcnt lgkmcnt(0)" ::: "memory"); \
     _Pragma("unroll") for (int d = 0; d < 4; ++d) _Pragma("unroll") for (int r = 0; r < 16; ++r) o[d][r] *= al_l[crow(r, hi)]; } } while (0)
@@ -416,7 +423,8 @@
   const int nun_wg = vcu < NUNITS ? (NUNITS - 1 - vcu) / G + 1 : 0, T = nun_wg * NT;
 #define ABAR() do { asm volatile("s_waitcnt lgkmcnt(0)" ::: "memory"); __builtin_amdgcn_s_barrier(); asm volatile("" ::: "memory"); } while (0)
 #define VWAIT() asm volatile("s_waitcnt vmcnt(0)" ::: "memory")
-#define DMA_T(t_) do { const int ui_ = (t_) / NT, j_ = (t_) - ui_ * NT, un_ = vcu + ui_ * G; DMA_TILE(j_, (un_ >> 7), ((un_ >> 3) & 15), ((t_) % 3)); } while (0)
+#define DMA_TK(t_) do { const int ui_ = (t_) / NT, j_ = (t_) - ui_ * NT, un_ = vcu + ui_ * G; DMA_K(j_, (un_ >> 7), ((un_ >> 3) & 15), ((t_) % 3)); } while (0)
+#define DMA_TV(t_) do { const int ui_ = (t_) / NT, j_ = (t_) - ui_ * NT, un_ = vcu + ui_ * G; DMA_V(j_, (un_ >> 7), ((un_ >> 3) & 15), ((t_) % 3)); } while (0)
 #define LOADQ(un_) do { const int qb_ = (un_) & 7, h_ = ((un_) >> 3) & 15, b_ = (un_) >> 7; const bf16_t* Qw = Q + (size_t)(b_ * SEQ + qb_ * 256 + wid * QBLK + r32) * 3072 + h_ * 192 + hi * 8; \
     _Pragma("unroll") for (int d0 = 0; d0 < NQREG; ++d0) qr[d0] = *reinterpret_cast<const bf16x8*>(Qw + d0 * 16); \
     _Pragma("unroll") for (int d0 = NQREG; d0 < 12; ++d0) *reinterpret_cast<bf16x8*>(Qr + (d0 - NQREG) * 8192) = *reinterpret_cast<const bf16x8*>(Qw + d0 * 16); } while (0)
@@ -436,17 +444,18 @@
   bf16_t* epi = (bf16_t*)(lds + RING_BYTES + NW * 64 * 4 + SHM_QR + wid * 4096);
   if (T > 0) {
     float m_reg = -1e30f, l_reg = 0, mn, al; f32x16 o[4] = {}; bf16x8 qr[NQREG]; f32x16 p0, p1; bf16x8 pa0, pa1, pa2, pa3;
-    DMA_T(0); DMA_T(1);
+    if (half == 1) { DMA_TK(0); DMA_TK(1); } else { DMA_TV(0); DMA_TV(1); }
     LOADQ(vcu);
     VWAIT(); __syncthreads();
     if (half == 1) ABAR();
     int slot = 0, pslot = 2, t = 0;
-#define SEG_S() do { if (half == 1 && t + 2 < T) DMA_T(t + 2); \
+#define SEG_S() do { const bool vis_ = (half == 0) && t >= 1 && t + 1 < T; \
+      if (half == 1) { if (t + 2 < T) DMA_TK(t + 2); } else if (vis_) DMA_TV(t + 1); \
       partialSM(p0, p1, m_reg, mn, al); RESC(al); finishSM(p0, p1, al, l_reg, pa0, pa1, pa2, pa3); \
-      if (half == 0) VWAIT(); SBAR(); ABAR(); pslot = slot; slot = slot == 2 ? 0 : slot + 1; ++t; } while (0)
+      if (half == 0) { if (vis_) asm volatile("s_waitcnt vmcnt(4)" ::: "memory"); else VWAIT(); } \
+      SBAR(); ABAR(); pslot = slot; slot = slot == 2 ? 0 : slot + 1; ++t; } while (0)
     for (int ui = 0; ui < nun_wg; ++ui) {
       SBAR();
-      if (half == 0 && t >= 1 && t + 1 < T) DMA_T(t + 1);
       if (ui > 0) {
         pv_d0(o, vb0 + pslot * SLOT_V, pa0, pa1, pa2, pa3);
         EPILOGUE(vcu + (ui - 1) * G);
@@ -461,7 +470,6 @@
       SEG_S();
       for (int j = 1; j < NT; ++j) {
         SBAR();
-        if (half == 0 && t + 1 < T) DMA_T(t + 1);
         qkt(p0, p1, K_lds + slot * SLOT_K, qr, Qr, kbase); SBAR();
         pv_d0(o, vb0 + pslot * SLOT_V, pa0, pa1, pa2, pa3);
         if (half == 1) VWAIT();
@@ -477,11 +485,13 @@
   asm volatile("s_waitcnt vmcnt(0)" ::: "memory"); __syncthreads();
 #undef ABAR
 #undef VWAIT
-#undef DMA_T
+#undef DMA_TK
+#undef DMA_TV
 #undef LOADQ
 #undef EPILOGUE
 #undef KROW
-#undef DMA_TILE
+#undef DMA_K
+#undef DMA_V
 #undef TILE_SYNC
 #undef RESC
 }
@@ -553,7 +563,6 @@
 constexpr int N_PHASES = 12;
 constexpr int MISC_OFF = 163840 - 256; static_assert(att::SHM_ATTN <= MISC_OFF, "LDS map");
 
-struct Args { const float* in[19]; float* out; unsigned char* ws; int ph_lo, ph_hi; };
 
 struct Frame {
     LAS unsigned char* lds;
@@ -561,22 +570,56 @@
     unsigned char* ws;
 };
 
-__device__ __forceinline__ void tr_item(const float* W, int K, int N, bf16_t* WT, const float* gk, LAS float* scr, int item, int lane, bool mla_reorder = false) {
-    const int nblk = N / 32, kb = item / nblk, nb = item % nblk, k0 = 64 * kb, n0 = 32 * nb;
-    const int d0 = mla_reorder ? (nb < 32 ? n0 : (nb < 34 ? n0 + 2048 : n0 - 64)) : n0;
-    f32x4 wv[8];
-#pragma unroll
-    for (int i = 0; i < 8; ++i) wv[i] = *(const f32x4*)(W + (size_t)(k0 + 8 * i + (lane >> 3)) * N + n0 + (lane & 7) * 4);
-#pragma unroll
-    for (int i = 0; i < 8; ++i) { const int kk = 8 * i + (lane >> 3); f32x4 v = wv[i]; if (gk) v = v * gk[k0 + kk];
-        LAS float* d = scr + kk * 33 + (lane & 7) * 4; d[0] = v[0]; d[1] = v[1]; d[2] = v[2]; d[3] = v[3]; }
+struct Args { const float* in[19]; float* out; unsigned char* ws; int ph_lo, ph_hi; };
+struct TrDesc { const float* W; bf16_t* WT; const float* gk; int K, N, item; bool reorder; };
+__device__ __forceinline__ void tr_load(const TrDesc& d, int lane, f32x4 (&wv)[8]) {
+    const int nblk = d.N / 32, kb = d.item / nblk, nb = d.item % nblk, k0 = 64 * kb, n0 = 32 * nb;
+#pragma unroll
+    for (int i = 0; i < 8; ++i) wv[i] = *(const f32x4*)(d.W + (size_t)(k0 + 8 * i + (lane >> 3)) * d.N + n0 + (lane & 7) * 4);
+}
+__device__ __forceinline__ void tr_finish(const TrDesc& d, int lane, const f32x4 (&wv)[8], LAS float* scr) {
+    const int nblk = d.N / 32, kb = d.item / nblk, nb = d.item % nblk, k0 = 64 * kb, n0 = 32 * nb;
+    const int d0 = d.reorder ? (nb < 32 ? n0 : (nb < 34 ? n0 + 2048 : n0 - 64)) : n0;
+#pragma unroll
+    for (int i = 0; i < 8; ++i) { const int kk = 8 * i + (lane >> 3); f32x4 v = wv[i]; if (d.gk) v = v * d.gk[k0 + kk];
+        LAS float* p = scr + kk * 33 + (lane & 7) * 4; p[0] = v[0]; p[1] = v[1]; p[2] = v[2]; p[3] = v[3]; }
     asm volatile("s_waitcnt lgkmcnt(0)" ::: "memory");
     const int c = lane & 7;
 #pragma unroll
-    for (int j = 0; j < 4; ++j) { const int n = (lane >> 3) + 8 * j; const LAS float* s = scr + (8 * c) * 33 + n;
-        u32x4 o; o.x = cvt_pk_bf16(s[0 * 33], s[1 * 33]); o.y = cvt_pk_bf16(s[2 * 33], s[3 * 33]); o.z = cvt_pk_bf16(s[4 * 33], s[5 * 33]); o.w = cvt_pk_bf16(s[6 * 33], s[7 * 33]);
-        *(u32x4*)(WT + (size_t)(d0 + n) * K + k0 + 8 * c) = o; }
+    for (int j = 0; j < 4; ++j) { const int n = (lane >> 3) + 8 * j; const LAS float* sp = scr + (8 * c) * 33 + n;
+        u32x4 o; o.x = cvt_pk_bf16(sp[0 * 33], sp[1 * 33]); o.y = cvt_pk_bf16(sp[2 * 33], sp[3 * 33]); o.z = cvt_pk_bf16(sp[4 * 33], sp[5 * 33]); o.w = cvt_pk_bf16(sp[6 * 33], sp[7 * 33]);
+        *(u32x4*)(d.WT + (size_t)(d0 + n) * d.K + k0 + 8 * c) = o; }
     asm volatile("s_waitcnt lgkmcnt(0)" ::: "memory");
+}
+constexpr int I_WIN = 32 * 128, I_WG = 4 * 8 * 16, I_WOUT = 32 * 64, I_WMLA = 32 * 98, I_WUQ = 8 * 96, I_WUKV = 8 * 128, I_WMO = 32 * 64;
+constexpr int I_LIST0 = I_WIN + I_WG + I_WOUT, I_LIST1 = I_WMLA + I_WUQ + I_WUKV, I_LIST2 = I_WMO;
+__device__ __forceinline__ TrDesc tr_desc(const Args& a, int list, int r) {
+    unsigned char* ws = a.ws; TrDesc d; d.gk = nullptr; d.reorder = false;
+    if (list == 0) {
+        if (r < I_WIN) { d.W = a.in[8]; d.WT = (bf16_t*)(ws + WS_WIN); d.K = DM; d.N = 4096; d.item = r; return d; } r -= I_WIN;
+        if (r < I_WG) { const int g = r / 128; d.W = a.in[9] + (size_t)g * 512 * 512; d.WT = (bf16_t*)(ws + WS_WG) + (size_t)g * 512 * 512; d.K = 512; d.N = 512; d.item = r % 128; return d; } r -= I_WG;
+        d.W = a.in[12]; d.WT = (bf16_t*)(ws + WS_WOUT); d.K = DM; d.N = DM; d.item = r; return d;
+    }
+    if (list == 1) {
+    if (r < I_WMLA) { d.W = a.in[13]; d.WT = (bf16_t*)(ws + WS_WMLA); d.K = DM; d.N = 3136; d.item = r; d.reorder = true; return d; } r -= I_WMLA;
+    if (r < I_WUQ) { d.W = a.in[16]; d.WT = (bf16_t*)(ws + WS_WUQ); d.K = 512; d.N = 3072; d.item = r; d.gk = a.in[14]; return d; } r -= I_WUQ;
+    { d.W = a.in[17]; d.WT = (bf16_t*)(ws + WS_WUKV); d.K = 512; d.N = 4096; d.item = r; d.gk = a.in[15]; return d; } }
+    d.W = a.in[18]; d.WT = (bf16_t*)(ws + WS_WMO); d.K = DM; d.N = DM; d.item = r; return d;
+}
+__device__ __forceinline__ void tr_run(const Args& a, int list, int first, int stride, int lane, LAS float* scr, int n_end = -1) {
+    const int n = n_end >= 0 ? n_end : (list == 0 ? I_LIST0 : (list == 1 ? I_LIST1 : I_LIST2));
+    int it = first; if (it >= n) return;
+    TrDesc d = tr_desc(a, list, it); f32x4 wv[8]; tr_load(d, lane, wv);
+    for (;;) {
+        const int nit = it + stride; const bool more = nit < n;
+        TrDesc dn = d; f32x4 wn[8];
+        if (more) { dn = tr_desc(a, list, nit); tr_load(dn, lane, wn); }
+        tr_finish(d, lane, wv, scr);
+        if (!more) break;
+#pragma unroll
+        for (int i = 0; i < 8; ++i) wv[i] = wn[i];
+        d = dn; it = nit;
+    }
 }
 
 __device__ __forceinline__ void gemv_item(const float* c, const float* c_ctx, const float* ada_w, const float* ada_b, float* mod, int it, int lane) {
@@ -661,7 +704,8 @@
 #define DBL_MASK 0
 #endif
 
-#define SEAM(k) do { if (IN(k) && IN((k) + 1)) { if ((k) == 0) grid.sync(); else xcd_barrier(bar); } } while (0)
+#define SEAM(k) do { if (IN(k) && IN((k) + 1)) xcd_barrier(bar); } while (0)
+    if (args.ph_hi > 4096) grid.sync();
     volatile LAS unsigned* MISC = (volatile LAS unsigned*)(F.lds + MISC_OFF);
     if (F.tid < 16) MISC[F.tid] = 0u;
     __syncthreads();
@@ -681,18 +725,13 @@
     if (IN(0)) { FRESH();
         LAS float* scr = (LAS float*)(F.lds + F.wave * 16384);
         constexpr int I_GEMV = 2 * 32 * 24;
-        constexpr int I_WIN = 32 * 128, I_WG = 4 * 8 * 16, I_WOUT = 32 * 64, I_WMLA = 32 * 98, I_WUQ = 8 * 96, I_WUKV = 8 * 128, I_WMO = 32 * 64;
-        constexpr int NITEMS = I_GEMV + I_WIN + I_WG + I_WOUT + I_WMLA + I_WUQ + I_WUKV + I_WMO;
-        for (int it = F.gw; it < NITEMS; it += F.NGW) {
-            int r = it;
-            if (r < I_GEMV) { gemv_item(c, c_ctx, ada_w, ada_b, mod, r, F.lane); continue; } r -= I_GEMV;
-            if (r < I_WIN) { tr_item(args.in[8], DM, 4096, WIN, nullptr, scr, r, F.lane); continue; } r -= I_WIN;
-            if (r < I_WG) { const int g = r / 128; tr_item(args.in[9] + (size_t)g * 512 * 512, 512, 512, WG + (size_t)g * 512 * 512, nullptr, scr, r % 128, F.lane); continue; } r -= I_WG;
-            if (r < I_WOUT) { tr_item(args.in[12], DM, DM, WOUT, nullptr, scr, r, F.lane); continue; } r -= I_WOUT;
-            if (r < I_WMLA) { tr_item(args.in[13], DM, 3136, WMLA, nullptr, scr, r, F.lane, true); continue; } r -= I_WMLA;
-            if (r < I_WUQ) { tr_item(args.in[16], 512, 3072, WUQ, args.in[14], scr, r, F.lane); continue; } r -= I_WUQ;
-            if (r < I_WUKV) { tr_item(args.in[17], 512, 4096, WUKV, args.in[15], scr, r, F.lane); continue; } r -= I_WUKV;
-            tr_item(args.in[18], DM, DM, WMO, nullptr, scr, r, F.lane);
+        if (F.G == 256) {
+            if (F.wave < 3) gemv_item(c, c_ctx, ada_w, ada_b, mod, (int)blockIdx.x * 3 + F.wave, F.lane);
+            const int b0 = (int)blockIdx.x * 26 + (F.wave < 3 ? F.wave * 2 : 6 + (F.wave - 3) * 4);
+            tr_run(args, 0, b0, 1, F.lane, scr, b0 + (F.wave < 3 ? 2 : 4));
+        } else {
+            for (int it = F.gw; it < I_GEMV; it += F.NGW) gemv_item(c, c_ctx, ada_w, ada_b, mod, it, F.lane);
+            tr_run(args, 0, F.gw, F.NGW, F.lane, scr); tr_run(args, 1, F.gw, F.NGW, F.lane, scr); tr_run(args, 2, F.gw, F.NGW, F.lane, scr);
         }
         for (int i = gtid; i < (NMLA - 3136) * DM / 8; i += NTHR) *(u32x4*)(WMLA + (size_t)3136 * DM + (size_t)i * 8) = (u32x4){0u, 0u, 0u, 0u};
         if (gtid < 1024) { const int pos = gtid >> 4, i = gtid & 15; const float fr = powf(10000.f, -(float)i / 16.f); const float ang = (float)pos * fr; float sn, cs; sincosf(ang, &sn, &cs); tab[gtid] = (f32x2){cs, sn}; }
@@ -714,6 +753,8 @@
         pg8::Gemm g{H, WIN, MT, 4096, DM, DM, DM, 0}; pg8::StaticOrder S; S.init(MT, 4096, F.G, (int)blockIdx.x);
         pg8::EpiPoolIn E{U, SG};
         pg8::gemm_phase<pg8::EpiPoolIn>(F.lds, g, S, E);
+        if (F.G == 256 && (int)blockIdx.x >= 128)
+            tr_run(args, 1, ((int)blockIdx.x - 128) * NWAVES + F.wave, 128 * NWAVES, threadIdx.x & 63, (LAS float*)(F.lds + F.wave * 16384));
     }
     SEAM(2);
     if (IN(3)) { FRESH();
@@ -741,6 +782,11 @@
         pg8::Gemm g{Z, WOUT, MT, DM, DM, DM, DM, 0}; pg8::StaticOrder S; S.init(MT, DM, F.G, (int)blockIdx.x);
         pg8::EpiPlain E{Y, DM};
         pg8::gemm_phase<pg8::EpiPlain>(F.lds, g, S, E);
+        if (F.G == 256 && (int)blockIdx.x >= 64) {
+            const int lb = (int)blockIdx.x - 64;
+            if (F.wave < 4) gemv_item(c, c_ctx, ada_w, ada_b, mod, 768 + lb * 4 + F.wave, threadIdx.x & 63);
+            else tr_run(args, 2, lb * 4 + (F.wave - 4), 192 * 4, threadIdx.x & 63, (LAS float*)(F.lds + F.wave * 16384));
+        }
     }
     SEAM(5);
     if (IN(6)) { FRESH();
```

Measured after the change: 1.719 ms. -4.4%, faster.
